# Optimization experiments

Hardware: AMD Instinct MI355X
Metric: run time of the kernel (lower is better)

Reference implementation:

```python
"""Hybrid autoregressive decoder trunk, DEPTH layers, all mixers causal.

Even layers: one combined input projection feeds two parallel head groups,
  A = LongNet-style dilated sliding-window attention (mixture of three (window, dilation)
      patterns combined by softmax denominators), and
  B = PoolFormer-style multi-scale trailing pooling (windows 2/4/8/16, pool minus token),
  each multiplied by its own SiLU gate path, concatenated, one output projection.
Odd layers: one combined input projection feeds
  C = chunked gMLP spatial gating unit (causal 128x128 position mixing per head group), and
  D = S5 complex-diagonal MIMO state-space layer (ZOH, associative scan) with GLU,
  each multiplied by a SiLU gate path, concatenated, one output projection.
Every layer: pre-RMSNorm mixer sub-layer, residual; pre-RMSNorm 4-head cross-attention
into the memory tokens, residual. Final RMSNorm.

Inputs:  x (BATCH, SEQ, D_MODEL), mem (BATCH, MEM_LEN, D_MODEL), per-layer parameters.
Output:  (BATCH, SEQ, D_MODEL).
"""
import math
import jax, jax.numpy as jnp
from jax import lax

D_MODEL = 1024
BATCH = 8
SEQ = 2048
DEPTH = 4

MEM_LEN = 256
EXPAND = 2
MIX_WIDTH = EXPAND * D_MODEL
A_WIDTH = MIX_WIDTH // 2
A_HEAD_DIM = 64
A_HEADS = A_WIDTH // A_HEAD_DIM
A_PATTERNS = ((128, 1), (512, 4), (2048, 16))
A_BLOCK = 128
B_WIDTH = MIX_WIDTH - A_WIDTH
POOL_WINDOWS = (2, 4, 8, 16)
B_GROUP = B_WIDTH // len(POOL_WINDOWS)
C_WIDTH = D_MODEL
C_CHUNK = 128
C_GROUPS = 4
C_GROUP_DIM = C_WIDTH // C_GROUPS
D_WIDTH = D_MODEL // 2
S5_GROUP_DIM = 16
S5_GROUPS = D_WIDTH // S5_GROUP_DIM
S5_STATE = 64
X_HEADS = 4
X_HEAD_DIM = D_MODEL // X_HEADS
N_EVEN = (DEPTH + 1) // 2
N_ODD = DEPTH // 2
EPS = 1e-6
NEG = -1e30


def rms_norm(x, g):
    xf = x.astype(jnp.float32)
    y = xf * lax.rsqrt(jnp.mean(xf * xf, axis=-1, keepdims=True) + EPS)
    return (y * g.astype(jnp.float32)).astype(x.dtype)


def _dilated_pattern(q, k, v, window, dilation):
    '''One (window, dilation) pattern: query t attends to t, t-d, t-2d, ..., t-window.
    Keys are gathered by stride: positions with equal residue mod d form a dilated
    sequence in which the window is window//d; that sequence is swept in banded blocks.
    q, k, v: (B, S, H, dh). Returns normalised output (B, S, H, dh) and log-sum-exp (B, S, H).'''
    b, s, h, dh = q.shape
    d = dilation
    L = s // d
    w = window // d
    nb = -(-L // A_BLOCK)
    lp = nb * A_BLOCK
    n = b * d

    def to_dilated(t):
        t = t.reshape(b, L, d, h, dh).transpose(0, 2, 1, 3, 4).reshape(n, L, h, dh)
        return jnp.pad(t, ((0, 0), (0, lp - L), (0, 0), (0, 0)))

    def band(t):
        tp = jnp.pad(t, ((0, 0), (A_BLOCK, 0), (0, 0), (0, 0))).reshape(n, nb + 1, A_BLOCK, h, dh)
        return jnp.concatenate([tp[:, :-1], tp[:, 1:]], axis=2)

    qb = to_dilated(q).reshape(n, nb, A_BLOCK, h, dh)
    kb = band(to_dilated(k))
    vb = band(to_dilated(v))
    i = jnp.arange(A_BLOCK)[:, None]
    j = jnp.arange(2 * A_BLOCK)[None, :]
    dist = i + A_BLOCK - j
    blk = jnp.arange(nb)[:, None, None]
    valid = (dist >= 0) & (dist <= w) & ((j >= A_BLOCK) | (blk > 0))
    sc = jnp.einsum('nbihd,nbjhd->nbhij', qb, kb, preferred_element_type=jnp.float32)
    sc = jnp.where(valid[None, :, None], sc, NEG)
    m = jnp.max(sc, axis=-1, keepdims=True)
    p = jnp.exp(sc - m)
    den = jnp.sum(p, axis=-1, keepdims=True)
    o = jnp.einsum('nbhij,nbjhd->nbihd', (p / den).astype(v.dtype), vb)
    lse = (m + jnp.log(den))[..., 0].transpose(0, 1, 3, 2)

    def from_dilated(t):
        rest = t.shape[3:]
        t = t.reshape((n, lp) + rest)[:, :L]
        return t.reshape((b, d, L) + rest).swapaxes(1, 2).reshape((b, s) + rest)

    return from_dilated(o), from_dilated(lse)


def dilated_attention(q, k, v):
    '''Mixture of dilated patterns, outputs weighted by their softmax denominators.'''
    outs, lses = zip(*[_dilated_pattern(q, k, v, w, d) for (w, d) in A_PATTERNS])
    wts = jax.nn.softmax(jnp.stack(lses, axis=0), axis=0)
    o = jnp.sum(jnp.stack(outs, axis=0).astype(jnp.float32) * wts[..., None], axis=0)
    return o.astype(q.dtype)


def multiscale_pool(v, pool_w, pool_scale):
    '''Causal trailing-mean pooling per channel group (cumulative-sum form), minus the token,
    then per-group linear map and per-channel scale. v: (B, S, B_WIDTH).'''
    b, s, _ = v.shape
    vf = v.astype(jnp.float32)
    c0 = jnp.pad(jnp.cumsum(vf, axis=1), ((0, 0), (1, 0), (0, 0)))
    pos = jnp.arange(1, s + 1, dtype=jnp.float32)[None, :, None]
    groups = []
    for g, w in enumerate(POOL_WINDOWS):
        sl = slice(g * B_GROUP, (g + 1) * B_GROUP)
        cg = c0[..., sl]
        lower = jnp.pad(cg, ((0, 0), (w - 1, 0), (0, 0)))[:, :s]
        mean = (cg[:, 1:] - lower) / jnp.minimum(pos, float(w))
        groups.append(mean - vf[..., sl])
    pooled = jnp.stack(groups, axis=2).astype(v.dtype)
    mixed = jnp.einsum('bsgc,gcd->bsgd', pooled, pool_w).reshape(b, s, B_WIDTH)
    return mixed * pool_scale


def spatial_gating(u, v, ln_g, ln_b, w_s, b_s):
    '''gMLP spatial gating within chunks of C_CHUNK positions: u * (W_s LN(v) + b),
    W_s causal (lower-triangular incl. diagonal), one per head group.'''
    b, s, _ = u.shape
    vf = v.astype(jnp.float32)
    mu = jnp.mean(vf, axis=-1, keepdims=True)
    var = jnp.mean(jnp.square(vf - mu), axis=-1, keepdims=True)
    vn = ((vf - mu) * lax.rsqrt(var + EPS) * ln_g.astype(jnp.float32) + ln_b.astype(jnp.float32)).astype(v.dtype)
    nc = s // C_CHUNK
    vc = vn.reshape(b, nc, C_CHUNK, C_GROUPS, C_GROUP_DIM)
    mask = jnp.tril(jnp.ones((C_CHUNK, C_CHUNK), dtype=bool))
    w = jnp.where(mask[None], w_s, jnp.zeros_like(w_s))
    mixed = jnp.einsum('gij,bnjgc->bnigc', w, vc) + b_s.T[None, None, :, :, None]
    return u * mixed.reshape(b, s, C_WIDTH)


def _ssm_combine(e1, e2):
    a1r, a1i, b1r, b1i = e1
    a2r, a2i, b2r, b2i = e2
    return (a2r * a1r - a2i * a1i,
            a2r * a1i + a2i * a1r,
            a2r * b1r - a2i * b1i + b2r,
            a2r * b1i + a2i * b1r + b2i)


def s5_ssm(u, a_re, a_im, log_dt, b_re, b_im, c_re, c_im, d_skip, w1, w2):
    '''S5 layer: per channel group (16 channels) one 64-dim complex diagonal state,
    ZOH discretisation, associative scan over positions, y = Re(C h) + D u, GELU, GLU.'''
    bsz, s, _ = u.shape
    f32 = jnp.float32
    uf = u.astype(f32).reshape(bsz, s, S5_GROUPS, S5_GROUP_DIM)
    ar, ai = a_re.astype(f32), a_im.astype(f32)
    dt = jnp.exp(log_dt.astype(f32))[:, None]
    mag = jnp.exp(dt * ar)
    abar_re = mag * jnp.cos(dt * ai)
    abar_im = mag * jnp.sin(dt * ai)
    nr, ni = abar_re - 1.0, abar_im
    inv = 1.0 / (ar * ar + ai * ai)
    coef_re = (nr * ar + ni * ai) * inv
    coef_im = (ni * ar - nr * ai) * inv
    br, bi = b_re.astype(f32), b_im.astype(f32)
    bbar_re = coef_re[..., None] * br - coef_im[..., None] * bi
    bbar_im = coef_re[..., None] * bi + coef_im[..., None] * br
    bu_re = jnp.einsum('bsgh,gph->bsgp', uf, bbar_re)
    bu_im = jnp.einsum('bsgh,gph->bsgp', uf, bbar_im)
    shape_a = (1, s, S5_GROUPS, S5_STATE)
    a_seq_re = jnp.broadcast_to(abar_re[None, None], shape_a)
    a_seq_im = jnp.broadcast_to(abar_im[None, None], shape_a)
    _, _, h_re, h_im = lax.associative_scan(_ssm_combine, (a_seq_re, a_seq_im, bu_re, bu_im), axis=1)
    y = (jnp.einsum('bsgp,ghp->bsgh', h_re, c_re.astype(f32))
         - jnp.einsum('bsgp,ghp->bsgh', h_im, c_im.astype(f32))
         + d_skip.astype(f32).reshape(S5_GROUPS, S5_GROUP_DIM) * uf)
    y = jax.nn.gelu(y.reshape(bsz, s, D_WIDTH)).astype(u.dtype)
    return (y @ w1) * jax.nn.sigmoid(y @ w2)


def memory_cross_attention(h, mem_n, w_q, w_kv, w_o):
    b, s, _ = h.shape
    m = mem_n.shape[1]
    q = (h @ w_q).reshape(b, s, X_HEADS, X_HEAD_DIM)
    kv = (mem_n @ w_kv).reshape(b, m, 2, X_HEADS, X_HEAD_DIM)
    k, v = kv[:, :, 0], kv[:, :, 1]
    sc = jnp.einsum('bshd,bmhd->bhsm', q, k, preferred_element_type=jnp.float32) * (X_HEAD_DIM ** -0.5)
    p = jax.nn.softmax(sc, axis=-1).astype(v.dtype)
    o = jnp.einsum('bhsm,bmhd->bshd', p, v).reshape(b, s, D_MODEL)
    return o @ w_o


def setup_inputs(seed: int = 0) -> dict:
    key = jax.random.key(seed)
    ks = iter(jax.random.split(key, 40))

    def nrm(shape, scale):
        return scale * jax.random.normal(next(ks), shape, jnp.float32)

    def gain(shape):
        return 1.0 + nrm(shape, 0.05)

    return {
        'x': nrm((BATCH, SEQ, D_MODEL), 1.0),
        'mem': nrm((BATCH, MEM_LEN, D_MODEL), 1.0),
        'norm_ab': gain((N_EVEN, D_MODEL)),
        'w_in_ab': nrm((N_EVEN, D_MODEL, 4 * A_WIDTH + 2 * B_WIDTH), D_MODEL ** -0.5),
        'pool_w': nrm((N_EVEN, len(POOL_WINDOWS), B_GROUP, B_GROUP), B_GROUP ** -0.5),
        'pool_scale': gain((N_EVEN, B_WIDTH)),
        'w_out_ab': nrm((N_EVEN, A_WIDTH + B_WIDTH, D_MODEL), (A_WIDTH + B_WIDTH) ** -0.5),
        'norm_cd': gain((N_ODD, D_MODEL)),
        'w_in_cd': nrm((N_ODD, D_MODEL, 3 * C_WIDTH + 2 * D_WIDTH), D_MODEL ** -0.5),
        'sgu_ln_g': gain((N_ODD, C_WIDTH)),
        'sgu_ln_b': nrm((N_ODD, C_WIDTH), 0.02),
        'sgu_w': nrm((N_ODD, C_GROUPS, C_CHUNK, C_CHUNK), C_CHUNK ** -0.5),
        'sgu_b': gain((N_ODD, C_GROUPS, C_CHUNK)),
        's5_a_re': -0.5 + nrm((N_ODD, S5_GROUPS, S5_STATE), 0.01),
        's5_a_im': jnp.pi * jnp.arange(S5_STATE, dtype=jnp.float32)[None, None, :] + nrm((N_ODD, S5_GROUPS, S5_STATE), 0.01),
        's5_log_dt': jax.random.uniform(next(ks), (N_ODD, S5_GROUPS), jnp.float32, math.log(1e-3), math.log(1e-1)),
        's5_b_re': nrm((N_ODD, S5_GROUPS, S5_STATE, S5_GROUP_DIM), (2 * S5_GROUP_DIM) ** -0.5),
        's5_b_im': nrm((N_ODD, S5_GROUPS, S5_STATE, S5_GROUP_DIM), (2 * S5_GROUP_DIM) ** -0.5),
        's5_c_re': nrm((N_ODD, S5_GROUPS, S5_GROUP_DIM, S5_STATE), S5_STATE ** -0.5),
        's5_c_im': nrm((N_ODD, S5_GROUPS, S5_GROUP_DIM, S5_STATE), S5_STATE ** -0.5),
        's5_d': nrm((N_ODD, D_WIDTH), 1.0),
        'glu_w1': nrm((N_ODD, D_WIDTH, D_WIDTH), D_WIDTH ** -0.5),
        'glu_w2': nrm((N_ODD, D_WIDTH, D_WIDTH), D_WIDTH ** -0.5),
        'w_out_cd': nrm((N_ODD, C_WIDTH + D_WIDTH, D_MODEL), (C_WIDTH + D_WIDTH) ** -0.5),
        'norm_x': gain((DEPTH, D_MODEL)),
        'w_xq': nrm((DEPTH, D_MODEL, D_MODEL), D_MODEL ** -0.5),
        'w_xkv': nrm((DEPTH, D_MODEL, 2 * D_MODEL), D_MODEL ** -0.5),
        'w_xo': nrm((DEPTH, D_MODEL, D_MODEL), D_MODEL ** -0.5),
        'mem_norm': gain((D_MODEL,)),
        'final_norm': gain((D_MODEL,)),
    }


def reference(x, mem, norm_ab, w_in_ab, pool_w, pool_scale, w_out_ab,
              norm_cd, w_in_cd, sgu_ln_g, sgu_ln_b, sgu_w, sgu_b,
              s5_a_re, s5_a_im, s5_log_dt, s5_b_re, s5_b_im, s5_c_re, s5_c_im, s5_d,
              glu_w1, glu_w2, w_out_cd, norm_x, w_xq, w_xkv, w_xo, mem_norm, final_norm):
    b, s, _ = x.shape
    mem_n = rms_norm(mem, mem_norm)
    for layer in range(DEPTH):
        i = layer // 2
        if layer % 2 == 0:
            hn = rms_norm(x, norm_ab[i])
            z = hn @ w_in_ab[i]
            q, k, v, g_a, v_b, g_b = jnp.split(
                z, [A_WIDTH, 2 * A_WIDTH, 3 * A_WIDTH, 4 * A_WIDTH, 4 * A_WIDTH + B_WIDTH], axis=-1)
            q = q.reshape(b, s, A_HEADS, A_HEAD_DIM) * (A_HEAD_DIM ** -0.5)
            k = k.reshape(b, s, A_HEADS, A_HEAD_DIM)
            v = v.reshape(b, s, A_HEADS, A_HEAD_DIM)
            a_out = dilated_attention(q, k, v).reshape(b, s, A_WIDTH) * jax.nn.silu(g_a)
            b_out = multiscale_pool(v_b, pool_w[i], pool_scale[i]) * jax.nn.silu(g_b)
            y = jnp.concatenate([a_out, b_out], axis=-1) @ w_out_ab[i]
        else:
            hn = rms_norm(x, norm_cd[i])
            z = hn @ w_in_cd[i]
            u_c, v_c, g_c, x_d, g_d = jnp.split(
                z, [C_WIDTH, 2 * C_WIDTH, 3 * C_WIDTH, 3 * C_WIDTH + D_WIDTH], axis=-1)
            c_out = spatial_gating(u_c, v_c, sgu_ln_g[i], sgu_ln_b[i], sgu_w[i], sgu_b[i]) * jax.nn.silu(g_c)
            d_out = s5_ssm(x_d, s5_a_re[i], s5_a_im[i], s5_log_dt[i], s5_b_re[i], s5_b_im[i],
                           s5_c_re[i], s5_c_im[i], s5_d[i], glu_w1[i], glu_w2[i]) * jax.nn.silu(g_d)
            y = jnp.concatenate([c_out, d_out], axis=-1) @ w_out_cd[i]
        x = x + y
        x = x + memory_cross_attention(rms_norm(x, norm_x[layer]), mem_n, w_xq[layer], w_xkv[layer], w_xo[layer])
    return rms_norm(x, final_norm)
```

## Files before the change

### kernel.hip

```cpp
#include <hip/hip_runtime.h>
#include <hip/hip_cooperative_groups.h>
#include <cstdio>
#include <cstdint>
namespace cg = cooperative_groups;

typedef unsigned short bf16_t;
typedef float f32x4 __attribute__((ext_vector_type(4)));
typedef unsigned u32x4 __attribute__((ext_vector_type(4)));
typedef unsigned u32x2 __attribute__((ext_vector_type(2)));

constexpr int BATCH = 8, SEQ = 2048, DM = 1024, M = BATCH * SEQ, MEML = 256, MM = BATCH * MEML;
constexpr float EPS = 1e-6f;
constexpr int NT = 512;
constexpr int LDS_BYTES = 147456;

constexpr size_t MiB = 1u << 20;
constexpr size_t WS_RS = 1 * MiB;
constexpr size_t WS_LNS = 2 * MiB;
constexpr size_t WS_SGUW = 3 * MiB;
constexpr size_t WS_XB = 8 * MiB;
constexpr size_t WS_B0 = 40 * MiB, WS_B1 = 72 * MiB, WS_B2 = 104 * MiB, WS_B3 = 136 * MiB;
constexpr size_t WS_KVX = 168 * MiB;
constexpr size_t WS_VTX = 184 * MiB;
constexpr int WIN_LD = 1088;
constexpr size_t WS_WIN = 200 * MiB;
constexpr size_t WS_WUT = 248 * MiB;
constexpr size_t WS_WOAB = 216 * MiB;
constexpr size_t WS_WOCD = 224 * MiB;
constexpr size_t WS_WXQ = 230 * MiB;
constexpr size_t WS_WXO = 238 * MiB;
constexpr size_t WS_GLU = 246 * MiB;
constexpr size_t WS_END = 253 * MiB;
constexpr size_t WS_WKVT = WS_B0;
constexpr size_t WS_MEMNB = WS_B1;
constexpr size_t WS_PWT = WS_B2;
constexpr size_t WS_WVB = WS_B2 + 2 * MiB;

struct Params { const float* in[30]; float* out; unsigned char* ws; };

#define GAS __attribute__((address_space(1)))
template <class T> __device__ __forceinline__ T gld(const void* p) { return *(const GAS T*)p; }
template <class T> __device__ __forceinline__ void gst(void* p, T v) { *(GAS T*)p = v; }
#ifndef WT_STORES
#define WT_STORES 1
#endif
__device__ __forceinline__ void wst8(void* base, size_t off, u32x2 v) {
#if WT_STORES
    const __amdgpu_buffer_rsrc_t r = __builtin_amdgcn_make_buffer_rsrc(base, (short)0, 0x7fffffff, 0x00020000);
    __builtin_amdgcn_raw_buffer_store_b64(v, r, (unsigned)off, 0, 16);
#else
    *(GAS u32x2*)((unsigned char*)base + off) = v;
#endif
}
__device__ __forceinline__ void wst4(void* base, size_t off, float v) {
    const __amdgpu_buffer_rsrc_t r = __builtin_amdgcn_make_buffer_rsrc(base, (short)0, 0x7fffffff, 0x00020000);
    __builtin_amdgcn_raw_buffer_store_b32(__float_as_uint(v), r, (unsigned)off, 0, 16);
}
__device__ __forceinline__ void wst16(void* base, size_t off, u32x4 v) {
#if WT_STORES
    const __amdgpu_buffer_rsrc_t r = __builtin_amdgcn_make_buffer_rsrc(base, (short)0, 0x7fffffff, 0x00020000);
    __builtin_amdgcn_raw_buffer_store_b128(v, r, (unsigned)off, 0, 16);
#else
    *(GAS u32x4*)((unsigned char*)base + off) = v;
#endif
}
__device__ __forceinline__ void st16(void* base, size_t off, u32x4 v, const bool wt) { if (wt) wst16(base, off, v); else *(GAS u32x4*)((unsigned char*)base + off) = v; }
__device__ __forceinline__ int tid_l() { int t = threadIdx.x; asm volatile("" : "+v"(t)); return t; }
__device__ __forceinline__ int bid_l() { int b = blockIdx.x; asm volatile("" : "+s"(b)); return b; }
__device__ __forceinline__ float quad_rows_sum(float v) {
    { const auto r = __builtin_amdgcn_permlane16_swap(__float_as_uint(v), __float_as_uint(v), false, false); v = __uint_as_float(r[0]) + __uint_as_float(r[1]); }
    { const auto r = __builtin_amdgcn_permlane32_swap(__float_as_uint(v), __float_as_uint(v), false, false); v = __uint_as_float(r[0]) + __uint_as_float(r[1]); }
    return v;
}
__device__ __forceinline__ float quad_rows_max(float v) {
    { const auto r = __builtin_amdgcn_permlane16_swap(__float_as_uint(v), __float_as_uint(v), false, false); v = fmaxf(__uint_as_float(r[0]), __uint_as_float(r[1])); }
    { const auto r = __builtin_amdgcn_permlane32_swap(__float_as_uint(v), __float_as_uint(v), false, false); v = fmaxf(__uint_as_float(r[0]), __uint_as_float(r[1])); }
    return v;
}
__device__ __forceinline__ float bf2f(bf16_t v) { return __uint_as_float(((unsigned)v) << 16); }
__device__ __forceinline__ bf16_t f2bf(float f) { unsigned u = __float_as_uint(f); u += 0x7fffu + ((u >> 16) & 1u); return (bf16_t)(u >> 16); }
__device__ __forceinline__ float wave_sum(float v) {
#pragma unroll
    for (int o = 1; o < 64; o <<= 1) v += __shfl_xor(v, o);
    return v;
}
__device__ __forceinline__ float wave_max(float v) {
#pragma unroll
    for (int o = 1; o < 64; o <<= 1) v = fmaxf(v, __shfl_xor(v, o));
    return v;
}
__device__ __forceinline__ float half_sum32(float v) {
#pragma unroll
    for (int o = 1; o < 32; o <<= 1) v += __shfl_xor(v, o);
    return v;
}
__device__ __forceinline__ float silu_f(float x) { return x / (1.0f + expf(-x)); }
__device__ __forceinline__ float sigmoid_f(float x) { return 1.0f / (1.0f + expf(-x)); }
__device__ __forceinline__ float gelu_tanh_f(float x) { return 0.5f * x * (1.0f + tanhf(0.7978845608028654f * (x + 0.044715f * x * x * x))); }
__device__ __forceinline__ float rstd_of(const float* RS, int row) { return rsqrtf(((gld<float>(RS + row) + gld<float>(RS + M + row)) + (gld<float>(RS + 2 * M + row) + gld<float>(RS + 3 * M + row))) * (1.0f / DM) + EPS); }
__device__ __forceinline__ float fsilu(float x) { return x * __builtin_amdgcn_rcpf(1.0f + __builtin_amdgcn_exp2f(-1.4426950408889634f * x)); }
__device__ __forceinline__ float fsigmoid(float x) { return __builtin_amdgcn_rcpf(1.0f + __builtin_amdgcn_exp2f(-1.4426950408889634f * x)); }
typedef float cvt_f32x2 __attribute__((ext_vector_type(2)));
typedef __bf16 cvt_bf16x2 __attribute__((ext_vector_type(2)));
__device__ __forceinline__ unsigned cvt_pk_bf16(float lo, float hi) { const cvt_f32x2 v = {lo, hi}; return __builtin_bit_cast(unsigned, __builtin_convertvector(v, cvt_bf16x2)); }
__device__ __forceinline__ float bflo(unsigned w) { return __uint_as_float(w << 16); }
__device__ __forceinline__ float bfhi(unsigned w) { return __uint_as_float(w & 0xffff0000u); }

__device__ __forceinline__ void conv_job(unsigned char* lds, const float* src, int ldn, int n0, int Nrows, int K, bf16_t* dst, const float* rs, float scale, int& tc, int ldd = 0, const bool wt = true) {
    if (ldd == 0) ldd = K;
    const int tid = tid_l(), lane = tid & 63, wid = tid >> 6;
    float* T = (float*)lds + wid * (64 * 65);
    const int nnt = Nrows / 64, ntile = (K / 64) * nnt, gw = blockIdx.x * (NT / 64) + wid, ngw = gridDim.x * (NT / 64);
    const int r4 = lane >> 4, c16 = lane & 15;
    for (int t = ((gw - tc) % ngw + ngw) % ngw; t < ntile; t += ngw) {
        const int kt = t / nnt, nt = t % nnt, k0 = kt * 64, nn0 = nt * 64;
        f32x4 v[16];
#pragma unroll
        for (int i = 0; i < 16; ++i) v[i] = gld<f32x4>(src + (size_t)(k0 + r4 + 4 * i) * ldn + n0 + nn0 + 4 * c16);
#pragma unroll
        for (int i = 0; i < 16; ++i) { const int kk = r4 + 4 * i; const float sc = rs ? scale * gld<float>(rs + k0 + kk) : scale; float* tp = T + kk * 65 + 4 * c16;
            tp[0] = v[i].x * sc; tp[1] = v[i].y * sc; tp[2] = v[i].z * sc; tp[3] = v[i].w * sc; }
        __builtin_amdgcn_wave_barrier();
#pragma unroll
        for (int j = 0; j < 8; ++j) { const int nn = (lane >> 3) + 8 * j, kc = (lane & 7) * 8; const float* tp = T + kc * 65 + nn; u32x4 o;
            o.x = cvt_pk_bf16(tp[0], tp[65]); o.y = cvt_pk_bf16(tp[2 * 65], tp[3 * 65]); o.z = cvt_pk_bf16(tp[4 * 65], tp[5 * 65]); o.w = cvt_pk_bf16(tp[6 * 65], tp[7 * 65]);
            st16(dst, ((size_t)(nn0 + nn) * ldd + k0 + kc) * 2, o, wt); }
        __builtin_amdgcn_wave_barrier();
    }
    tc += ntile;
}

__device__ __forceinline__ void conv_inproj(unsigned char* lds, const Params& p, int l, int& tc, const bool wt = true) {
    unsigned char* wsl = p.ws; asm volatile("" : "+s"(wsl));
    bf16_t* W = (bf16_t*)(wsl + WS_WIN);
    const int i = l >> 1;
    if ((l & 1) == 0) {
        const float* src = p.in[3] + (size_t)i * 1024 * 6144; const float* g = p.in[2] + i * 1024;
        conv_job(lds, src, 6144, 0, 1024, 1024, W, g, 0.125f * 1.4426950408889634f, tc, WIN_LD, wt);
        conv_job(lds, src, 6144, 1024, 3072, 1024, W + (size_t)1024 * WIN_LD, g, 1.0f, tc, WIN_LD, wt);
        conv_job(lds, src, 6144, 5120, 1024, 1024, W + (size_t)4096 * WIN_LD, g, 1.0f, tc, WIN_LD, wt);
    } else {
        const float* src = p.in[8] + (size_t)i * 1024 * 4096; const float* g = p.in[7] + i * 1024;
        conv_job(lds, src, 4096, 0, 4096, 1024, W, g, 1.0f, tc, WIN_LD, wt);
    }
}

template <class Epi>
__device__ __forceinline__ void ngemm(unsigned char* lds, const bf16_t* A1, const bf16_t* A2, int K1, int lda, const bf16_t* Bt, int Mrows, int N, int K, const Epi& E) {
    float* As = (float*)lds;
    float* Bs = As + 32 * 68;
    const int tid = tid_l(), tx = tid & 31, ty = tid >> 5;
    const int ntm = Mrows / 64, ntn = N / 256;
    for (int tile = blockIdx.x; tile < ntm * ntn; tile += gridDim.x) {
        const int tm = tile % ntm, tn = tile / ntm;
        float acc[4][8];
#pragma unroll
        for (int r = 0; r < 4; ++r)
#pragma unroll
            for (int j = 0; j < 8; ++j) acc[r][j] = 0.f;
        for (int k0 = 0; k0 < K; k0 += 32) {
            { const int r = tid >> 3, kc = (tid & 7) * 4;
              const bf16_t* ap = (k0 < K1) ? (A1 + (size_t)(tm * 64 + r) * lda + k0 + kc) : (A2 + (size_t)(tm * 64 + r) * lda + (k0 - K1) + kc);
              const u32x2 w = *(const u32x2*)ap;
              As[(kc + 0) * 68 + r] = __uint_as_float(w.x << 16); As[(kc + 1) * 68 + r] = __uint_as_float(w.x & 0xffff0000u);
              As[(kc + 2) * 68 + r] = __uint_as_float(w.y << 16); As[(kc + 3) * 68 + r] = __uint_as_float(w.y & 0xffff0000u); }
            { const int n = tid >> 1, kc = (tid & 1) * 16;
              const bf16_t* bp = Bt + (size_t)(tn * 256 + n) * K + k0 + kc;
#pragma unroll
              for (int h = 0; h < 2; ++h) { const u32x4 w = *(const u32x4*)(bp + 8 * h); const int kk = kc + 8 * h;
                  Bs[(kk + 0) * 260 + n] = __uint_as_float(w.x << 16); Bs[(kk + 1) * 260 + n] = __uint_as_float(w.x & 0xffff0000u);
                  Bs[(kk + 2) * 260 + n] = __uint_as_float(w.y << 16); Bs[(kk + 3) * 260 + n] = __uint_as_float(w.y & 0xffff0000u);
                  Bs[(kk + 4) * 260 + n] = __uint_as_float(w.z << 16); Bs[(kk + 5) * 260 + n] = __uint_as_float(w.z & 0xffff0000u);
                  Bs[(kk + 6) * 260 + n] = __uint_as_float(w.w << 16); Bs[(kk + 7) * 260 + n] = __uint_as_float(w.w & 0xffff0000u); } }
            __syncthreads();
#pragma unroll 8
            for (int k = 0; k < 32; ++k) {
                const f32x4 a = *(const f32x4*)(As + k * 68 + ty * 4);
                float b[8];
#pragma unroll
                for (int j = 0; j < 8; ++j) b[j] = Bs[k * 260 + tx + 32 * j];
#pragma unroll
                for (int j = 0; j < 8; ++j) { acc[0][j] += a.x * b[j]; acc[1][j] += a.y * b[j]; acc[2][j] += a.z * b[j]; acc[3][j] += a.w * b[j]; }
            }
            __syncthreads();
        }
#pragma unroll
        for (int r = 0; r < 4; ++r) E.row(tm * 64 + ty * 4 + r, tn * 256 + tx, acc[r]);
    }
}

namespace pg8 {
#define PG8_LAS __attribute__((address_space(3)))
typedef short bf16x8 __attribute__((ext_vector_type(8)));
constexpr int BM = 256, BK = 64, HALF = 128, HTB = HALF * BK * 2, STAGE_BYTES = 8 * HTB, NXCD = 8, WGM = 8;
__host__ __device__ __forceinline__ int lds_byte(int r, int c) { const int st = (r >> 4) * 2 + (c >> 5), rr = r & 15, cc = c & 31, ob = rr * 64 + cc * 2; return st * 1024 + (ob ^ (((ob >> 9) & 1) << 5)); }
__host__ __device__ __forceinline__ void stage_rc(int b, int& R, int& C) { const int st = b / 1024, sb = b % 1024, swz = sb ^ (((sb >> 9) & 1) << 5); R = (st >> 1) * 16 + swz / 64; C = (st & 1) * 32 + (swz % 64) / 2; }
__host__ __device__ __forceinline__ int perm32(int rho) { const int n = rho >> 4, i = rho & 15; return 8 * (i >> 2) + 4 * n + (i & 3); }
struct Unit { int pm, pn; };
struct Gemm { const bf16_t* A1; const bf16_t* A2; int nt1; int lda; const bf16_t* Bt; int M, N, K; int a_grp, a_skip, b_grp, b_skip; int vG, vc; int ldb; const bf16_t* Bt2; int nsplit; };
struct StaticOrder {
    int nM, nN, nwg, G, c;
    __device__ void init(int M_, int N_, int G_, int c_) { nM = M_ / BM; nN = N_ / BM; nwg = nM * nN; G = G_; c = c_; }
    __device__ bool next(int i, Unit& u) const {
        const long L = (long)i * G + c; if (L >= nwg) return false;
        int wgid = (int)L; { const int q = nwg / NXCD, r = nwg % NXCD, xcd = wgid % NXCD, off = wgid / NXCD; wgid = (xcd < r ? xcd * (q + 1) : r * (q + 1) + (xcd - r) * q) + off; }
        const int nig = WGM * nN, gid = wgid / nig, fm = gid * WGM, gsz = (nM - fm) < WGM ? (nM - fm) : WGM;
        u.pm = fm + ((wgid % nig) % gsz); u.pn = (wgid % nig) / gsz; return true;
    }
};
__device__ __forceinline__ int static_unit(int M_, int N_, int G, int c, int i) {
    const int nM = M_ / BM, nN = N_ / BM, nwg = nM * nN; const long L = (long)i * G + c; if (L >= nwg) return -1;
    int wgid = (int)L; { const int q = nwg / NXCD, r = nwg % NXCD, xcd = wgid % NXCD, off = wgid / NXCD; wgid = (xcd < r ? xcd * (q + 1) : r * (q + 1) + (xcd - r) * q) + off; }
    const int nig = WGM * nN, gid = wgid / nig, fm = gid * WGM, gsz = (nM - fm) < WGM ? (nM - fm) : WGM;
    return (fm + ((wgid % nig) % gsz)) * 65536 + (wgid % nig) / gsz;
}
template <class Epi, bool TAIL = true>
__device__ __forceinline__ void gemm_phase(PG8_LAS unsigned char* lds, const Gemm g, const Epi& E) {
    const int tid = tid_l(), wid = __builtin_amdgcn_readfirstlane(tid >> 6), lane = tid & 63, wr = wid >> 2, wc = wid & 3, fr = lane & 15, fq = lane >> 4;
    if (g.vG > 0 && g.vc < 0) return;
    StaticOrder S; S.init(g.M, g.N, g.vG > 0 ? g.vG : (int)gridDim.x, g.vG > 0 ? g.vc : bid_l());
    const int K = g.K, nt = K / BK, nt1 = g.nt1;
    unsigned voffA[2], voffB[2];
#pragma unroll
    for (int i = 0; i < 2; ++i) { int R, C; stage_rc(tid * 16 + i * 8192, R, C); const int Rb = (R & ~31) + perm32(R & 31);
        voffA[i] = (unsigned)(R * g.lda + C) * 2u; voffB[i] = (unsigned)(Rb * g.ldb + C) * 2u; }
    const size_t kstep = (size_t)(BK * 2);
    const size_t hstepA = (size_t)HALF * g.lda * 2, tstepA = 2 * hstepA;
    const size_t hstepB = (size_t)HALF * g.ldb * 2, tstepB = 2 * hstepB;
    const unsigned ldsw = (unsigned)wid * 1024u;
    const int aoff = lds_byte(wr * 64 + fr, fq * 8), boff = lds_byte(wc * 32 + fr, fq * 8);
#define PG8_SA(b, h) (((b) * 2 + (h)) * HTB)
#define PG8_SB(b, h) ((4 + (b) * 2 + (h)) * HTB)
#define PG8_STAGE(bufoff, gbase, voff) do { _Pragma("unroll") for (int _i = 0; _i < 2; ++_i) \
        __builtin_amdgcn_global_load_lds((const unsigned*)((const char*)(gbase) + (voff)[_i]), (PG8_LAS unsigned*)(lds + (bufoff) + ldsw + _i * 8192), 16, 0, 0); } while (0)
#define PG8_LDA(dst, b, h) do { _Pragma("unroll") for (int m = 0; m < 4; ++m) _Pragma("unroll") for (int k = 0; k < 2; ++k) dst[m][k] = *(const PG8_LAS bf16x8*)(lds + PG8_SA(b, h) + aoff + m * 2048 + k * 1024); } while (0)
#define PG8_LDB(dst, b, h) do { _Pragma("unroll") for (int n = 0; n < 2; ++n) _Pragma("unroll") for (int k = 0; k < 2; ++k) dst[n][k] = *(const PG8_LAS bf16x8*)(lds + PG8_SB(b, h) + boff + n * 2048 + k * 1024); } while (0)
#define PG8_MMA(ai, bj, At, Bt) do { __builtin_amdgcn_s_setprio(1); _Pragma("unroll") for (int m = 0; m < 4; ++m) _Pragma("unroll") for (int n = 0; n < 2; ++n) _Pragma("unroll") for (int k = 0; k < 2; ++k) \
        acc[ai][bj][m][n] = __builtin_amdgcn_mfma_f32_16x16x32_bf16(Bt[n][k], At[m][k], acc[ai][bj][m][n], 0, 0, 0); __builtin_amdgcn_s_setprio(0); } while (0)
#define PG8_WAIT_V(n) asm volatile("s_waitcnt vmcnt(" #n ")" ::: "memory")
#define PG8_WAIT_L(n) asm volatile("s_waitcnt lgkmcnt(" #n ")" ::: "memory")
#define PG8_BAR __builtin_amdgcn_s_barrier()
#define PG8_SCHED __builtin_amdgcn_sched_barrier(0)
    Unit cur, nxt; int ui = 0;
    if (!S.next(0, cur)) return;
    PG8_LAS float* rtab = (PG8_LAS float*)(lds + 139264);
    if constexpr (Epi::HAS_ROWSCALE) {
        Unit tu;
        for (int i = 0; i < 4 && S.next(i, tu); ++i) if (tid < 256) rtab[i * 256 + tid] = E.row_scale(tu.pm * 256 + tid);
        asm volatile("s_waitcnt vmcnt(0) lgkmcnt(0)" ::: "memory"); __builtin_amdgcn_s_barrier();
    }
    f32x4 acc[2][2][4][2];
#pragma unroll
    for (int a = 0; a < 2; ++a)
#pragma unroll
        for (int b = 0; b < 2; ++b)
#pragma unroll
            for (int m = 0; m < 4; ++m)
#pragma unroll
                for (int n = 0; n < 2; ++n) acc[a][b][m][n] = (f32x4){0.f, 0.f, 0.f, 0.f};
    bf16x8 At[4][2], B0[2][2], B1[2][2];
#define PG8_TA(pm_) ((size_t)((pm_) + ((pm_) / g.a_grp) * g.a_skip) * tstepA)
#define PG8_TB(pn_) ((size_t)((pn_) + ((pn_) / g.b_grp) * g.b_skip) * tstepB)
#define PG8_BP(pn_) ((pn_) < g.nsplit ? (const char*)g.Bt + PG8_TB(pn_) : (const char*)g.Bt2 + PG8_TB((pn_) - g.nsplit))
    const char* cA1 = (const char*)g.A1 + PG8_TA(cur.pm); const char* cA2 = (const char*)g.A2 + PG8_TA(cur.pm) - (size_t)nt1 * kstep; const char* cB = PG8_BP(cur.pn);
    PG8_STAGE(PG8_SB(0, 0), cB, voffB); PG8_STAGE(PG8_SB(0, 1), cB + hstepB, voffB); PG8_STAGE(PG8_SA(0, 0), cA1, voffA); PG8_STAGE(PG8_SA(0, 1), cA1 + hstepA, voffA);
    if (wr == 1) PG8_BAR;
    PG8_WAIT_V(2); PG8_BAR;
    PG8_STAGE(PG8_SB(1, 0), cB + kstep, voffB); PG8_STAGE(PG8_SA(1, 0), cA1 + kstep, voffA); PG8_STAGE(PG8_SB(1, 1), cB + hstepB + kstep, voffB);
    PG8_WAIT_V(6); PG8_BAR;
    for (;;) {
        const bool has_next = S.next(ui + 1, nxt);
        const char* nA1 = has_next ? (const char*)g.A1 + PG8_TA(nxt.pm) : cA1; const char* nA2 = has_next ? (const char*)g.A2 + PG8_TA(nxt.pm) - (size_t)nt1 * kstep : cA2;
        const char* nB = has_next ? PG8_BP(nxt.pn) : cB;
        for (int t = 0; t < nt; t += 2) {
            const bool last = (t == nt - 2);
            const char* a1 = ((t + 1 < nt1) ? cA1 : cA2) + (size_t)(t + 1) * kstep;
            const char* a2 = last ? nA1 : ((t + 2 < nt1) ? cA1 : cA2) + (size_t)(t + 2) * kstep; const char* b2 = last ? nB : cB + (size_t)(t + 2) * kstep;
            const char* a3 = a2 + kstep; const char* b3 = b2 + kstep;
            const bool tail = TAIL && last && !has_next;
            PG8_LDB(B0, 0, 0); PG8_LDB(B1, 0, 1); PG8_SCHED; PG8_LDA(At, 0, 0); PG8_STAGE(PG8_SA(1, 1), a1 + hstepA, voffA);
            PG8_WAIT_V(8); PG8_WAIT_L(0); PG8_BAR; PG8_MMA(0, 0, At, B0); PG8_MMA(0, 1, At, B1); PG8_BAR; PG8_SCHED;
            PG8_LDA(At, 0, 1);
            if (!tail) { PG8_STAGE(PG8_SB(0, 0), b2, voffB); PG8_STAGE(PG8_SB(0, 1), b2 + hstepB, voffB); PG8_STAGE(PG8_SA(0, 0), a2, voffA); PG8_WAIT_V(8); } else { PG8_WAIT_V(2); }
            PG8_WAIT_L(0); PG8_BAR; PG8_MMA(1, 0, At, B0); PG8_MMA(1, 1, At, B1); PG8_BAR; PG8_SCHED;
            PG8_LDB(B0, 1, 0); PG8_LDB(B1, 1, 1); PG8_SCHED; PG8_LDA(At, 1, 0);
            if (!tail) { PG8_STAGE(PG8_SA(0, 1), a2 + hstepA, voffA); PG8_WAIT_V(8); } else { PG8_WAIT_V(0); }
            PG8_WAIT_L(0); PG8_BAR; PG8_MMA(0, 0, At, B0); PG8_MMA(0, 1, At, B1); PG8_BAR; PG8_SCHED;
            PG8_LDA(At, 1, 1);
            if (!tail) { PG8_STAGE(PG8_SB(1, 0), b3, voffB); PG8_STAGE(PG8_SB(1, 1), b3 + hstepB, voffB); PG8_STAGE(PG8_SA(1, 0), a3, voffA); PG8_WAIT_V(8); }
            PG8_WAIT_L(0); PG8_BAR; PG8_MMA(1, 0, At, B0); PG8_MMA(1, 1, At, B1); PG8_BAR; PG8_SCHED;
        }
        if (wr == 0) PG8_BAR;
#ifndef EPI_REP
#define EPI_REP 1
#endif
        if constexpr (Epi::MUTATES) { E.mut(acc, cur, wr, wc, fr, fq); }
        else if constexpr (Epi::HAS_ROWSCALE) { E.scaled(acc, cur, wr, wc, fr, fq, ui < 4 ? rtab + ui * 256 : (PG8_LAS float*)nullptr, !has_next); }
        else if constexpr (Epi::HAS_FUSED) { if (has_next) E(acc, cur, wr, wc, fr, fq); } else { E(acc, cur, wr, wc, fr, fq); if constexpr (Epi::IDEMPOTENT && EPI_REP > 1) { int er_ = 1; asm volatile("" : "+s"(er_)); if (er_) E(acc, cur, wr, wc, fr, fq); } }
        if (!has_next) break;
#pragma unroll
        for (int a = 0; a < 2; ++a)
#pragma unroll
            for (int b = 0; b < 2; ++b)
#pragma unroll
                for (int m = 0; m < 4; ++m)
#pragma unroll
                    for (int n = 0; n < 2; ++n) acc[a][b][m][n] = (f32x4){0.f, 0.f, 0.f, 0.f};
        cur = nxt; cA1 = nA1; cA2 = nA2; cB = nB; ++ui;
        if (wr == 1) PG8_BAR;
    }
    PG8_WAIT_V(0);
    PG8_BAR;
    if constexpr (Epi::HAS_FUSED) E.fused(acc, cur, wr, wc, fr, fq, lds);
#undef PG8_TA
#undef PG8_TB
#undef PG8_BP
#undef PG8_SA
#undef PG8_SB
#undef PG8_STAGE
#undef PG8_LDA
#undef PG8_LDB
#undef PG8_MMA
#undef PG8_WAIT_V
#undef PG8_WAIT_L
#undef PG8_BAR
#undef PG8_SCHED
}
}
typedef f32x4 AccT[2][2][4][2];

__device__ __forceinline__ u32x4 pack8(const f32x4 a, const f32x4 b) { u32x4 w; w.x = cvt_pk_bf16(a.x, a.y); w.y = cvt_pk_bf16(a.z, a.w); w.z = cvt_pk_bf16(b.x, b.y); w.w = cvt_pk_bf16(b.z, b.w); return w; }
struct EpiProj {
    static constexpr bool MUTATES = false;
    static constexpr bool HAS_ROWSCALE = true;
    static constexpr bool IDEMPOTENT = true;
    static constexpr bool HAS_FUSED = false;
    bf16_t* dst0; size_t seg_stride; const float* RS; unsigned silu_bits; float* LNS; int lns_seg; int use_rstd; int pitch; unsigned char* scr; unsigned hm_bits = 0u; bf16_t* seg0 = nullptr;
    __device__ __forceinline__ void row(int row, int colbase, float (&v)[8]) const {
        const float rs = use_rstd ? rstd_of(RS, row) : 1.0f;
        float s0 = 0.f, q0 = 0.f;
#pragma unroll
        for (int j = 0; j < 8; ++j) {
            const int col = colbase + 32 * j, seg = col >> 10, c = col & 1023;
            float x = v[j] * rs;
            s0 += x; q0 += x * x;
            if ((silu_bits >> (2 * seg + (c >> 9))) & 1u) x = silu_f(x);
            dst0[(size_t)seg * seg_stride + (((hm_bits >> seg) & 1u) ? ((size_t)(((row >> 11) * 16 + (c >> 6)) * 2048 + (row & 2047)) * 64 + (c & 63)) : ((size_t)row * pitch + c))] = f2bf(x);
        }
        if (LNS) {
            const int seg = colbase >> 10;
            if (seg == lns_seg) {
                s0 = half_sum32(s0); q0 = half_sum32(q0);
                if ((threadIdx.x & 31) == 0) { const int slot = (colbase & 1023) >> 8; LNS[(size_t)slot * M + row] = s0; LNS[(size_t)(4 + slot) * M + row] = q0; }
            }
        }
    }
    __device__ __forceinline__ float row_scale(int row) const { return use_rstd ? rstd_of(RS, row) : 1.0f; }
    __device__ __forceinline__ void operator()(const AccT& acc, const pg8::Unit& u, int wr, int wc, int fr, int fq) const { scaled(acc, u, wr, wc, fr, fq, (PG8_LAS float*)nullptr, true); }
    __device__ __forceinline__ void scaled(const AccT& acc, const pg8::Unit& u, int wr, int wc, int fr, int fq, PG8_LAS float* rtab, const bool wt) const {
        const int colt = u.pn * 256, seg = colt >> 10, cb = (colt & 1023) + wc * 32 + 8 * fq, row0 = u.pm * 256 + wr * 64 + fr;
        bf16_t* base = (seg == 0 && seg0) ? seg0 : dst0 + (size_t)seg * seg_stride;
        const bool st = (LNS != nullptr) && (seg == lns_seg);
        const bool act = (silu_bits >> (2 * seg + ((colt & 1023) >> 9))) & 1u;
        const bool hm = (hm_bits >> seg) & 1u;
        PG8_LAS float* P = (PG8_LAS float*)scr;
#pragma unroll
        for (int ai = 0; ai < 2; ++ai)
#pragma unroll
            for (int m = 0; m < 4; ++m) {
                const int row = row0 + ai * 128 + m * 16; const float rs = rtab ? rtab[ai * 128 + wr * 64 + m * 16 + fr] : row_scale(row);
                float s = 0.f, q = 0.f;
#pragma unroll
                for (int bj = 0; bj < 2; ++bj) {
                    f32x4 v0 = acc[ai][bj][m][0] * rs, v1 = acc[ai][bj][m][1] * rs;
                    if (st) { s += (v0.x + v0.y) + (v0.z + v0.w) + (v1.x + v1.y) + (v1.z + v1.w);
                              q += (v0.x * v0.x + v0.y * v0.y) + (v0.z * v0.z + v0.w * v0.w) + (v1.x * v1.x + v1.y * v1.y) + (v1.z * v1.z + v1.w * v1.w); }
                    if (act) { v0.x = fsilu(v0.x); v0.y = fsilu(v0.y); v0.z = fsilu(v0.z); v0.w = fsilu(v0.w); v1.x = fsilu(v1.x); v1.y = fsilu(v1.y); v1.z = fsilu(v1.z); v1.w = fsilu(v1.w); }
                    { const int c_ = cb + 128 * bj; const size_t off_ = hm ? ((size_t)(((row >> 11) * 16 + (c_ >> 6)) * 2048 + (row & 2047)) * 64 + (c_ & 63)) : ((size_t)row * pitch + c_);
                      if (wt) wst16(base, off_ * 2, pack8(v0, v1)); else gst<u32x4>((unsigned char*)base + off_ * 2, pack8(v0, v1)); }
                }
                if (st) { s = quad_rows_sum(s); q = quad_rows_sum(q);
                          if (fq == 0) { const int rl = ai * 128 + wr * 64 + m * 16 + fr; P[(rl * 4 + wc) * 2] = s; P[(rl * 4 + wc) * 2 + 1] = q; } }
            }
        if (st) {
            asm volatile("s_waitcnt lgkmcnt(0)" ::: "memory"); __builtin_amdgcn_s_barrier(); asm volatile("" ::: "memory");
            const int t = (wr * 4 + wc) * 64 + fr + 16 * fq;
            if (t < 256) { const float s = (P[(t * 4 + 0) * 2] + P[(t * 4 + 1) * 2]) + (P[(t * 4 + 2) * 2] + P[(t * 4 + 3) * 2]);
                           const float q = (P[(t * 4 + 0) * 2 + 1] + P[(t * 4 + 1) * 2 + 1]) + (P[(t * 4 + 2) * 2 + 1] + P[(t * 4 + 3) * 2 + 1]);
                           const int slot = (colt & 1023) >> 8; gst<float>(LNS + (size_t)slot * M + u.pm * 256 + t, s); gst<float>(LNS + (size_t)(4 + slot) * M + u.pm * 256 + t, q); }
        }
    }
};
struct EpiKV {
    static constexpr bool MUTATES = false;
    static constexpr bool HAS_ROWSCALE = false;
    static constexpr bool IDEMPOTENT = true;
    static constexpr bool HAS_FUSED = false;
    bf16_t* dst;
    __device__ __forceinline__ void row(int row, int colbase, float (&v)[8]) const {
#pragma unroll
        for (int j = 0; j < 8; ++j) { const int col = colbase + 32 * j; dst[(size_t)(col >> 11) * MM * 2048 + (size_t)row * 2048 + (col & 2047)] = f2bf(v[j]); }
    }
    __device__ __forceinline__ void operator()(const AccT& acc, const pg8::Unit& u, int wr, int wc, int fr, int fq) const {
        const int l = u.pn >> 3, cb = (u.pn & 7) * 256 + wc * 32 + 8 * fq, row0 = u.pm * 256 + wr * 64 + fr;
        bf16_t* base = dst + (size_t)l * MM * 2048;
#pragma unroll
        for (int ai = 0; ai < 2; ++ai)
#pragma unroll
            for (int m = 0; m < 4; ++m) { const int row = row0 + ai * 128 + m * 16;
#pragma unroll
                for (int bj = 0; bj < 2; ++bj) *(u32x4*)(base + (size_t)row * 2048 + cb + 128 * bj) = pack8(acc[ai][bj][m][0], acc[ai][bj][m][1]); }
    }
};
struct EpiGateA {
    static constexpr bool MUTATES = false;
    static constexpr bool HAS_ROWSCALE = false;
    static constexpr bool IDEMPOTENT = false;
    static constexpr bool HAS_FUSED = false;
    bf16_t* A0; const float* RS; int dry; bool wt = true;
    __device__ __forceinline__ void row(int row, int colbase, float (&v)[8]) const {
        const float rs = rstd_of(RS, row);
#pragma unroll
        for (int j = 0; j < 8; ++j) { bf16_t* q = A0 + (size_t)row * 1024 + colbase + 32 * j; *q = f2bf(bf2f(*q) * silu_f(v[j] * rs)); }
    }
    __device__ __forceinline__ void operator()(const AccT& acc, const pg8::Unit& u, int wr, int wc, int fr, int fq) const {
        const int cb = u.pn * 256 + wc * 32 + 8 * fq, row0 = u.pm * 256 + wr * 64 + fr;
#pragma unroll
        for (int ai = 0; ai < 2; ++ai) {
            float rsv[4]; u32x4 av[4][2];
#pragma unroll
            for (int m = 0; m < 4; ++m) { const int row = row0 + ai * 128 + m * 16; rsv[m] = rstd_of(RS, row);
#pragma unroll
                for (int bj = 0; bj < 2; ++bj) av[m][bj] = gld<u32x4>(A0 + (size_t)row * 1024 + cb + 128 * bj); }
#pragma unroll
            for (int m = 0; m < 4; ++m) {
                const int row = row0 + ai * 128 + m * 16; const float rs = rsv[m];
#pragma unroll
                for (int bj = 0; bj < 2; ++bj) {
                    f32x4 g0 = acc[ai][bj][m][0] * rs, g1 = acc[ai][bj][m][1] * rs;
                    g0.x = fsilu(g0.x); g0.y = fsilu(g0.y); g0.z = fsilu(g0.z); g0.w = fsilu(g0.w); g1.x = fsilu(g1.x); g1.y = fsilu(g1.y); g1.z = fsilu(g1.z); g1.w = fsilu(g1.w);
                    const size_t off = (size_t)row * 1024 + cb + 128 * bj;
                    const u32x4 a = av[m][bj];
                    const f32x4 o0 = (f32x4){bflo(a.x) * g0.x, bfhi(a.x) * g0.y, bflo(a.y) * g0.z, bfhi(a.y) * g0.w}, o1 = (f32x4){bflo(a.z) * g1.x, bfhi(a.z) * g1.y, bflo(a.w) * g1.z, bfhi(a.w) * g1.w};
                    if (!dry) st16(A0, off * 2, pack8(o0, o1), wt);
                }
            }
        }
    }
};
__device__ __forceinline__ float poolop(const bf16_t* U, int row, int c) {
    const int w = 2 << (c >> 8), t = row & (SEQ - 1), n = (t + 1 < w) ? (t + 1) : w;
    float s = 0.f;
    for (int i = 0; i < n; ++i) s += bf2f(U[(size_t)(row - i) * 1024 + c]);
    return s / (float)n - bf2f(U[(size_t)row * 1024 + c]);
}
struct EpiGateB {
    static constexpr bool MUTATES = false;
    static constexpr bool HAS_ROWSCALE = false;
    static constexpr bool IDEMPOTENT = false;
    static constexpr bool HAS_FUSED = true;
    bf16_t* A1; const bf16_t* U; const float* RS; int dry;
    __device__ __forceinline__ void row(int row, int colbase, float (&v)[8]) const {
        const float rs = rstd_of(RS, row);
#pragma unroll
        for (int j = 0; j < 8; ++j) { const int c = colbase + 32 * j; A1[(size_t)row * 1024 + c] = f2bf(poolop(U, row, c) * silu_f(v[j] * rs)); }
    }
    __device__ __forceinline__ void operator()(const AccT& acc, const pg8::Unit& u, int wr, int wc, int fr, int fq) const {
        const int cb = u.pn * 256 + wc * 32 + 8 * fq, row0 = u.pm * 256 + wr * 64 + fr, w = 2 << u.pn;
#pragma unroll
        for (int ai = 0; ai < 2; ++ai)
#pragma unroll
            for (int m = 0; m < 4; ++m) {
                const int row = row0 + ai * 128 + m * 16; const float rs = rstd_of(RS, row);
#pragma unroll
                for (int bj = 0; bj < 2; ++bj) {
                    f32x4 g0 = acc[ai][bj][m][0] * rs, g1 = acc[ai][bj][m][1] * rs;
                    g0.x = fsilu(g0.x); g0.y = fsilu(g0.y); g0.z = fsilu(g0.z); g0.w = fsilu(g0.w); g1.x = fsilu(g1.x); g1.y = fsilu(g1.y); g1.z = fsilu(g1.z); g1.w = fsilu(g1.w);
                    const size_t off = (size_t)row * 1024 + cb + 128 * bj;
                    const int t = row & (SEQ - 1), n = (t + 1 < w) ? (t + 1) : w;
                    const u32x4 c = gld<u32x4>(U + off);
                    f32x4 s0 = (f32x4){bflo(c.x), bfhi(c.x), bflo(c.y), bfhi(c.y)}, s1 = (f32x4){bflo(c.z), bfhi(c.z), bflo(c.w), bfhi(c.w)};
                    const f32x4 c0 = s0, c1 = s1;
                    for (int i = 1; i < w; ++i) if (i <= t) { const u32x4 a = gld<u32x4>(U + off - (size_t)i * 1024);
                        s0 += (f32x4){bflo(a.x), bfhi(a.x), bflo(a.y), bfhi(a.y)}; s1 += (f32x4){bflo(a.z), bfhi(a.z), bflo(a.w), bfhi(a.w)}; }
                    const float inv = 1.0f / (float)n;
                    if (!dry) wst16(A1, off * 2, pack8((s0 * inv - c0) * g0, (s1 * inv - c1) * g1));
                }
            }
    }
    __device__ __forceinline__ void fused(const AccT& acc, const pg8::Unit& u, int wr, int wc, int fr, int fq, PG8_LAS unsigned char* lds) const {
        const int R0 = u.pm * 256, C0 = u.pn * 256, w = 2 << u.pn, tid = (wr * 4 + wc) * 64 + fr + 16 * fq;
        const int tb = R0 & (SEQ - 1);
        float rsv[2][4];
#pragma unroll
        for (int ai = 0; ai < 2; ++ai)
#pragma unroll
            for (int m = 0; m < 4; ++m) rsv[ai][m] = rstd_of(RS, R0 + ai * 128 + wr * 64 + m * 16 + fr);
        for (int id = tid; id < 271 * 32; id += NT) { const int rl = id >> 5, ch = id & 31;
            if (rl >= 15 || tb != 0) *(PG8_LAS u32x4*)(lds + rl * 528 + ch * 16) = gld<u32x4>(U + (size_t)(R0 - 15 + rl) * 1024 + C0 + ch * 8); }
        asm volatile("s_waitcnt vmcnt(0) lgkmcnt(0)" ::: "memory"); __builtin_amdgcn_s_barrier(); asm volatile("" ::: "memory");
#pragma unroll
        for (int ai = 0; ai < 2; ++ai)
#pragma unroll
            for (int m = 0; m < 4; ++m) {
                const int rloc = ai * 128 + wr * 64 + m * 16 + fr, row = R0 + rloc; const float rs = rsv[ai][m];
                const int t = row & (SEQ - 1), n = (t + 1 < w) ? (t + 1) : w;
                const float inv = 1.0f / (float)n;
#pragma unroll
                for (int bj = 0; bj < 2; ++bj) {
                    f32x4 g0 = acc[ai][bj][m][0] * rs, g1 = acc[ai][bj][m][1] * rs;
                    g0.x = fsilu(g0.x); g0.y = fsilu(g0.y); g0.z = fsilu(g0.z); g0.w = fsilu(g0.w); g1.x = fsilu(g1.x); g1.y = fsilu(g1.y); g1.z = fsilu(g1.z); g1.w = fsilu(g1.w);
                    const PG8_LAS unsigned char* lp = lds + (15 + rloc) * 528 + (128 * bj + wc * 32 + 8 * fq) * 2;
                    const u32x4 c = *(const PG8_LAS u32x4*)lp;
                    f32x4 s0 = (f32x4){bflo(c.x), bfhi(c.x), bflo(c.y), bfhi(c.y)}, s1 = (f32x4){bflo(c.z), bfhi(c.z), bflo(c.w), bfhi(c.w)};
                    const f32x4 c0 = s0, c1 = s1;
                    for (int i = 1; i < n; ++i) { const u32x4 a = *(const PG8_LAS u32x4*)(lp - i * 528);
                        s0 += (f32x4){bflo(a.x), bfhi(a.x), bflo(a.y), bfhi(a.y)}; s1 += (f32x4){bflo(a.z), bfhi(a.z), bflo(a.w), bfhi(a.w)}; }
                    if (!dry) wst16(A1, ((size_t)row * 1024 + C0 + 128 * bj + wc * 32 + 8 * fq) * 2, pack8((s0 * inv - c0) * g0, (s1 * inv - c1) * g1));
                }
            }
    }
};
struct EpiGates {
    static constexpr bool MUTATES = false;
    static constexpr bool HAS_ROWSCALE = false;
    static constexpr bool IDEMPOTENT = false;
    static constexpr bool HAS_FUSED = true;
    EpiGateA ga; EpiGateB gb;
    __device__ __forceinline__ void row(int row, int colbase, float (&v)[8]) const { if (colbase < 1024) ga.row(row, colbase, v); else gb.row(row, colbase - 1024, v); }
    __device__ __forceinline__ void operator()(const AccT& acc, const pg8::Unit& u, int wr, int wc, int fr, int fq) const {
        if (u.pn < 4) { EpiGateA g2 = ga; g2.wt = false; g2(acc, u, wr, wc, fr, fq); }
        else { pg8::Unit v; v.pm = u.pm; v.pn = u.pn - 4; gb(acc, v, wr, wc, fr, fq); }
    }
    __device__ __forceinline__ void fused(const AccT& acc, const pg8::Unit& u, int wr, int wc, int fr, int fq, PG8_LAS unsigned char* lds) const {
        if (u.pn < 4) ga(acc, u, wr, wc, fr, fq);
        else { pg8::Unit v; v.pm = u.pm; v.pn = u.pn - 4; gb.fused(acc, v, wr, wc, fr, fq, lds); }
    }
};
struct EpiResid {
    static constexpr bool MUTATES = false;
    static constexpr bool HAS_ROWSCALE = false;
    static constexpr bool IDEMPOTENT = false;
    static constexpr bool HAS_FUSED = false;
    bf16_t* XB; float* RSn; unsigned char* scr; int dry; bool wt = true;
    __device__ __forceinline__ void row(int row, int colbase, float (&v)[8]) const {
        float q0 = 0.f;
#pragma unroll
        for (int j = 0; j < 8; ++j) { const int col = colbase + 32 * j; bf16_t* xp = XB + (size_t)row * 1024 + col; const float x = bf2f(*xp) + v[j]; *xp = f2bf(x); q0 += x * x; }
        q0 = half_sum32(q0);
        if ((threadIdx.x & 31) == 0) RSn[(size_t)(colbase >> 8) * M + row] = q0;
    }
    __device__ __forceinline__ void operator()(const AccT& acc, const pg8::Unit& u, int wr, int wc, int fr, int fq) const {
        const int cb = u.pn * 256 + wc * 32 + 8 * fq, row0 = u.pm * 256 + wr * 64 + fr;
        PG8_LAS float* P = (PG8_LAS float*)scr;
        u32x4 ov[2][4][2];
#pragma unroll
        for (int ai = 0; ai < 2; ++ai)
#pragma unroll
            for (int m = 0; m < 4; ++m)
#pragma unroll
                for (int bj = 0; bj < 2; ++bj) ov[ai][m][bj] = gld<u32x4>(XB + (size_t)(row0 + ai * 128 + m * 16) * 1024 + cb + 128 * bj);
#pragma unroll
        for (int ai = 0; ai < 2; ++ai)
#pragma unroll
            for (int m = 0; m < 4; ++m) {
                const int row = row0 + ai * 128 + m * 16; float q = 0.f;
#pragma unroll
                for (int bj = 0; bj < 2; ++bj) {
                    const u32x4 o = ov[ai][m][bj];
                    const f32x4 x0 = (f32x4){bflo(o.x), bfhi(o.x), bflo(o.y), bfhi(o.y)} + acc[ai][bj][m][0], x1 = (f32x4){bflo(o.z), bfhi(o.z), bflo(o.w), bfhi(o.w)} + acc[ai][bj][m][1];
                    if (!dry) st16(XB, ((size_t)row * 1024 + cb + 128 * bj) * 2, pack8(x0, x1), wt);
                    q += (x0.x * x0.x + x0.y * x0.y) + (x0.z * x0.z + x0.w * x0.w) + (x1.x * x1.x + x1.y * x1.y) + (x1.z * x1.z + x1.w * x1.w);
                }
                q = quad_rows_sum(q);
                if (fq == 0) P[(ai * 128 + wr * 64 + m * 16 + fr) * 4 + wc] = q;
            }
        asm volatile("s_waitcnt lgkmcnt(0)" ::: "memory"); __builtin_amdgcn_s_barrier(); asm volatile("" ::: "memory");
        const int t = (wr * 4 + wc) * 64 + fr + 16 * fq;
        if (t < 256 && !dry) wst4(RSn, ((size_t)u.pn * M + u.pm * 256 + t) * 4, (P[t * 4 + 0] + P[t * 4 + 1]) + (P[t * 4 + 2] + P[t * 4 + 3]));
    }
};
struct EpiGlu {
    static constexpr bool MUTATES = false;
    static constexpr bool HAS_ROWSCALE = false;
    static constexpr bool IDEMPOTENT = false;
    static constexpr bool HAS_FUSED = false;
    bf16_t* D; int dry;
    __device__ __forceinline__ void row(int row, int colbase, float (&v)[8]) const {
#pragma unroll
        for (int j = 0; j < 4; ++j) { const int c = (colbase >> 8) * 128 + (colbase & 255) + 32 * j; bf16_t* d = D + (size_t)row * 1024 + c;
            *d = f2bf(v[j] * sigmoid_f(v[j + 4]) * bf2f(*d)); }
    }
    __device__ __forceinline__ void operator()(const AccT& acc, const pg8::Unit& u, int wr, int wc, int fr, int fq) const {
        const int cb = u.pn * 128 + wc * 32 + 8 * fq, row0 = u.pm * 256 + wr * 64 + fr;
        u32x4 gv[2][4];
#pragma unroll
        for (int ai = 0; ai < 2; ++ai)
#pragma unroll
            for (int m = 0; m < 4; ++m) gv[ai][m] = gld<u32x4>(D + (size_t)(row0 + ai * 128 + m * 16) * 1024 + cb);
#pragma unroll
        for (int ai = 0; ai < 2; ++ai)
#pragma unroll
            for (int m = 0; m < 4; ++m) {
                const int row = row0 + ai * 128 + m * 16;
                const u32x4 g = gv[ai][m]; const f32x4 a0 = acc[ai][0][m][0], a1 = acc[ai][0][m][1], b0 = acc[ai][1][m][0], b1 = acc[ai][1][m][1];
                const f32x4 o0 = (f32x4){a0.x * fsigmoid(b0.x) * bflo(g.x), a0.y * fsigmoid(b0.y) * bfhi(g.x), a0.z * fsigmoid(b0.z) * bflo(g.y), a0.w * fsigmoid(b0.w) * bfhi(g.y)};
                const f32x4 o1 = (f32x4){a1.x * fsigmoid(b1.x) * bflo(g.z), a1.y * fsigmoid(b1.y) * bfhi(g.z), a1.z * fsigmoid(b1.z) * bflo(g.w), a1.w * fsigmoid(b1.w) * bfhi(g.w)};
                if (!dry) wst16(D, ((size_t)row * 1024 + cb) * 2, pack8(o0, o1));
            }
    }
};
struct EpiFold {
    static constexpr bool MUTATES = false;
    static constexpr bool HAS_ROWSCALE = false;
    static constexpr bool IDEMPOTENT = true;
    static constexpr bool HAS_FUSED = false;
    bf16_t* dst; const float* scale;
    __device__ __forceinline__ void row(int row, int colbase, float (&v)[8]) const {
#pragma unroll
        for (int j = 0; j < 8; ++j) dst[(size_t)row * WIN_LD + colbase + 32 * j] = f2bf(v[j] * scale[row]);
    }
    __device__ __forceinline__ void operator()(const AccT& acc, const pg8::Unit& u, int wr, int wc, int fr, int fq) const {
        const int cb = u.pn * 256 + wc * 32 + 8 * fq, row0 = u.pm * 256 + wr * 64 + fr;
#pragma unroll
        for (int ai = 0; ai < 2; ++ai)
#pragma unroll
            for (int m = 0; m < 4; ++m) { const int row = row0 + ai * 128 + m * 16; const float sc = gld<float>(scale + row);
#pragma unroll
                for (int bj = 0; bj < 2; ++bj) gst<u32x4>(dst + (size_t)row * WIN_LD + cb + 128 * bj, pack8(acc[ai][bj][m][0] * sc, acc[ai][bj][m][1] * sc)); }
    }
};
struct EpiSoftmaxP {
    static constexpr bool MUTATES = true;
    static constexpr bool HAS_ROWSCALE = false;
    static constexpr bool IDEMPOTENT = false;
    static constexpr bool HAS_FUSED = false;
    bf16_t* Pdst; const float* RSu; unsigned char* scr;
    __device__ __forceinline__ void row(int row, int colbase, float (&v)[8]) const { (void)row; (void)colbase; (void)v; }
    __device__ __forceinline__ void operator()(const AccT& acc, const pg8::Unit& u, int wr, int wc, int fr, int fq) const { (void)acc; (void)u; (void)wr; (void)wc; (void)fr; (void)fq; }
    __device__ __forceinline__ void mut(AccT& acc, const pg8::Unit& u, int wr, int wc, int fr, int fq) const {
        PG8_LAS float* P1 = (PG8_LAS float*)scr; PG8_LAS float* P2 = P1 + 1024; PG8_LAS float* R = P2 + 1024;
        { const int t = (wr * 4 + wc) * 64 + fr + 16 * fq;
          if (t < 256) R[t] = rsqrtf(((gld<float>(RSu + t) + gld<float>(RSu + (size_t)M + t)) + (gld<float>(RSu + (size_t)2 * M + t) + gld<float>(RSu + (size_t)3 * M + t))) * (1.0f / 1024.f) + EPS); }
#pragma unroll
        for (int ai = 0; ai < 2; ++ai)
#pragma unroll
            for (int m = 0; m < 4; ++m) { float mx = -3.0e38f;
#pragma unroll
                for (int bj = 0; bj < 2; ++bj)
#pragma unroll
                    for (int n = 0; n < 2; ++n) { const f32x4 x = acc[ai][bj][m][n]; mx = fmaxf(mx, fmaxf(fmaxf(x.x, x.y), fmaxf(x.z, x.w))); }
                mx = quad_rows_max(mx);
                if (fq == 0) P1[(ai * 128 + wr * 64 + m * 16 + fr) * 4 + wc] = mx; }
        asm volatile("s_waitcnt lgkmcnt(0)" ::: "memory"); __builtin_amdgcn_s_barrier(); asm volatile("" ::: "memory");
#pragma unroll
        for (int ai = 0; ai < 2; ++ai)
#pragma unroll
            for (int m = 0; m < 4; ++m) { const int rl = ai * 128 + wr * 64 + m * 16 + fr; const float rs = R[rl];
                const float mx = fmaxf(fmaxf(P1[rl * 4 + 0], P1[rl * 4 + 1]), fmaxf(P1[rl * 4 + 2], P1[rl * 4 + 3])); float sm = 0.f;
#pragma unroll
                for (int bj = 0; bj < 2; ++bj)
#pragma unroll
                    for (int n = 0; n < 2; ++n) { f32x4 x = acc[ai][bj][m][n];
                        x.x = __builtin_amdgcn_exp2f((x.x - mx) * rs); x.y = __builtin_amdgcn_exp2f((x.y - mx) * rs); x.z = __builtin_amdgcn_exp2f((x.z - mx) * rs); x.w = __builtin_amdgcn_exp2f((x.w - mx) * rs);
                        sm += (x.x + x.y) + (x.z + x.w); acc[ai][bj][m][n] = x; }
                sm = quad_rows_sum(sm);
                if (fq == 0) P2[rl * 4 + wc] = sm; }
        asm volatile("s_waitcnt lgkmcnt(0)" ::: "memory"); __builtin_amdgcn_s_barrier(); asm volatile("" ::: "memory");
        const int cb = u.pn * 256 + wc * 32 + 8 * fq;
#pragma unroll
        for (int ai = 0; ai < 2; ++ai)
#pragma unroll
            for (int m = 0; m < 4; ++m) { const int rl = ai * 128 + wr * 64 + m * 16 + fr;
                const float inv = 1.0f / ((P2[rl * 4 + 0] + P2[rl * 4 + 1]) + (P2[rl * 4 + 2] + P2[rl * 4 + 3]));
#pragma unroll
                for (int bj = 0; bj < 2; ++bj) wst16(Pdst, ((size_t)(u.pm * 256 + rl) * 1024 + cb + 128 * bj) * 2, pack8(acc[ai][bj][m][0] * inv, acc[ai][bj][m][1] * inv)); }
    }
};
struct EpiTile {
    static constexpr bool MUTATES = false;
    static constexpr bool HAS_ROWSCALE = false;
    static constexpr bool IDEMPOTENT = true;
    static constexpr bool HAS_FUSED = false;
    bf16_t* dst;
    __device__ __forceinline__ void row(int row, int colbase, float (&v)[8]) const {
#pragma unroll
        for (int j = 0; j < 8; ++j) dst[(size_t)row * 1024 + colbase + 32 * j] = f2bf(v[j]);
    }
    __device__ __forceinline__ void operator()(const AccT& acc, const pg8::Unit& u, int wr, int wc, int fr, int fq) const {
        const int cb = u.pn * 256 + wc * 32 + 8 * fq, row0 = u.pm * 256 + wr * 64 + fr;
#pragma unroll
        for (int ai = 0; ai < 2; ++ai)
#pragma unroll
            for (int m = 0; m < 4; ++m) { const int row = row0 + ai * 128 + m * 16;
#pragma unroll
                for (int bj = 0; bj < 2; ++bj) wst16(dst, ((size_t)row * 1024 + cb + 128 * bj) * 2, pack8(acc[ai][bj][m][0], acc[ai][bj][m][1])); }
    }
};
template <int FAST, class Epi, bool TAIL = true>
__device__ __forceinline__ void run_gemm(unsigned char* lds, const bf16_t* A1, const bf16_t* A2, int K1, const bf16_t* Bt, int Mrows, int N, int K, const Epi& E, int a_grp = 1 << 20, int a_skip = 0, int b_grp = 1 << 20, int b_skip = 0, int vG = 0, int vc = 0, int lda = 1024, int ldb = 0, const bf16_t* Bt2 = nullptr, int nsplit = 1 << 20) {
    if constexpr (FAST) { pg8::Gemm g{A1, A2, K1 / 64, lda, Bt, Mrows, N, K, a_grp, a_skip, b_grp, b_skip, vG, vc, ldb ? ldb : K, Bt2, nsplit}; pg8::gemm_phase<Epi, TAIL>((PG8_LAS unsigned char*)lds, g, E); }
    else ngemm(lds, A1, A2, K1, lda, Bt, Mrows, N, K, E);
}
__device__ __forceinline__ void zero_f32(float* p, int n) { for (int i = blockIdx.x * NT + tid_l(); i < n; i += gridDim.x * NT) p[i] = 0.f; }

__device__ __forceinline__ void init_rows(const Params& p) {
    unsigned char* wsl = p.ws; asm volatile("" : "+s"(wsl));
    const int tidl = tid_l(), lane = tidl & 63, gw = blockIdx.x * (NT / 64) + (tidl >> 6), ngw = gridDim.x * (NT / 64);
    float* RS = (float*)(wsl + WS_RS); bf16_t* XB = (bf16_t*)(wsl + WS_XB); bf16_t* MB = (bf16_t*)(wsl + WS_MEMNB);
    for (int row = gw; row < M; row += ngw) {
        const f32x4* xr = (const f32x4*)(p.in[0] + (size_t)row * DM) + lane; u32x2* xb = (u32x2*)(XB + (size_t)row * DM) + lane;
        float s = 0.f;
#pragma unroll
        for (int j = 0; j < 4; ++j) { const f32x4 v = gld<f32x4>(xr + 64 * j); s += v.x * v.x + v.y * v.y + v.z * v.z + v.w * v.w;
            u32x2 w; w.x = cvt_pk_bf16(v.x, v.y); w.y = cvt_pk_bf16(v.z, v.w); gst<u32x2>(XB + (size_t)row * DM + 4 * (lane + 64 * j), w); }
        s = wave_sum(s);
        if (lane < 4) RS[(size_t)lane * M + row] = (lane == 0) ? s : 0.f;
    }
    for (int row = gw; row < MM; row += ngw) {
        const f32x4* xr = (const f32x4*)(p.in[1] + (size_t)row * DM) + lane; const f32x4* gr = (const f32x4*)(p.in[28]) + lane; u32x2* xb = (u32x2*)(MB + (size_t)row * DM) + lane;
        f32x4 v[4]; float s = 0.f;
#pragma unroll
        for (int j = 0; j < 4; ++j) { v[j] = xr[64 * j]; s += v[j].x * v[j].x + v[j].y * v[j].y + v[j].z * v[j].z + v[j].w * v[j].w; }
        s = wave_sum(s); const float r = rsqrtf(s * (1.0f / DM) + EPS);
#pragma unroll
        for (int j = 0; j < 4; ++j) { const f32x4 g = gr[64 * j]; u32x2 w; w.x = (unsigned)f2bf(v[j].x * r * g.x) | ((unsigned)f2bf(v[j].y * r * g.y) << 16);
            w.y = (unsigned)f2bf(v[j].z * r * g.z) | ((unsigned)f2bf(v[j].w * r * g.w) << 16); xb[64 * j] = w; }
    }
}
__device__ __forceinline__ void cvt_wvb(const Params& p) {
    unsigned char* wsl = p.ws; asm volatile("" : "+s"(wsl));
    bf16_t* WVB = (bf16_t*)(wsl + WS_WVB);
    for (int e8 = blockIdx.x * NT + tid_l(); e8 < 2 * 4 * 1024 * 32; e8 += gridDim.x * NT) {
        const int c8 = e8 & 31, k = (e8 >> 5) & 1023, g = (e8 >> 15) & 3, i = e8 >> 17;
        const float* src = p.in[3] + (size_t)i * 1024 * 6144 + (size_t)k * 6144 + 4096 + g * 256 + 8 * c8; const float gn = p.in[2][i * 1024 + k];
        const f32x4 a = gld<f32x4>(src) * gn, c = gld<f32x4>(src + 4) * gn;
        wst16(WVB, (size_t)e8 * 16, pack8(a, c));
    }
}

__device__ __forceinline__ void cvt_wxqn(const Params& p) {
    unsigned char* wsl = p.ws; asm volatile("" : "+s"(wsl));
    bf16_t* W = (bf16_t*)(wsl + WS_WXQ);
    for (int e8 = blockIdx.x * NT + tid_l(); e8 < 4 * 1024 * 128; e8 += gridDim.x * NT) {
        const int i = (e8 >> 7) & 1023, l = e8 >> 17;
        const float* src = p.in[25] + (size_t)e8 * 8; const float gn = p.in[24][l * 1024 + i] * (0.0625f * 1.4426950408889634f);
        const f32x4 a = gld<f32x4>(src) * gn, c = gld<f32x4>(src + 4) * gn;
        wst16(W, (size_t)e8 * 16, pack8(a, c));
    }
}

__device__ __forceinline__ int dil_pos(int t, int s) { return (s < 129) ? (t - s) : (s < 258) ? (t - 4 * (s - 129)) : (t - 16 * (s - 258)); }
__device__ __forceinline__ void dil_attn_naive(const Params& p) {
    unsigned char* wsl = p.ws; asm volatile("" : "+s"(wsl));
    bf16_t* Q = (bf16_t*)(wsl + WS_B0); const bf16_t* Kb = (const bf16_t*)(wsl + WS_B1); const bf16_t* Vb = (const bf16_t*)(wsl + WS_B2);
    const int tidl = tid_l(), lane = tidl & 63, gw = blockIdx.x * (NT / 64) + (tidl >> 6), ngw = gridDim.x * (NT / 64);
    for (int item = gw; item < M * 16; item += ngw) {
        const int row = item >> 4, h = item & 15, t = row & (SEQ - 1), rowb = row - t;
        float q[64];
        { const u32x4* qp = (const u32x4*)(Q + (size_t)row * 1024 + h * 64);
#pragma unroll
          for (int i = 0; i < 8; ++i) { const u32x4 w = qp[i];
              q[8 * i + 0] = __uint_as_float(w.x << 16); q[8 * i + 1] = __uint_as_float(w.x & 0xffff0000u); q[8 * i + 2] = __uint_as_float(w.y << 16); q[8 * i + 3] = __uint_as_float(w.y & 0xffff0000u);
              q[8 * i + 4] = __uint_as_float(w.z << 16); q[8 * i + 5] = __uint_as_float(w.z & 0xffff0000u); q[8 * i + 6] = __uint_as_float(w.w << 16); q[8 * i + 7] = __uint_as_float(w.w & 0xffff0000u); } }
        float sc[7]; float mx = -3.0e38f;
#pragma unroll
        for (int i = 0; i < 7; ++i) {
            const int s = lane + 64 * i, pos = dil_pos(t, s); const bool valid = (s < 386) && (pos >= 0);
            float d = -3.0e38f;
            if (valid) { const u32x4* kp = (const u32x4*)(Kb + (size_t)(rowb + pos) * 1024 + h * 64); d = 0.f;
#pragma unroll
                for (int c = 0; c < 8; ++c) { const u32x4 w = kp[c];
                    d += q[8 * c + 0] * __uint_as_float(w.x << 16) + q[8 * c + 1] * __uint_as_float(w.x & 0xffff0000u) + q[8 * c + 2] * __uint_as_float(w.y << 16) + q[8 * c + 3] * __uint_as_float(w.y & 0xffff0000u)
                       + q[8 * c + 4] * __uint_as_float(w.z << 16) + q[8 * c + 5] * __uint_as_float(w.z & 0xffff0000u) + q[8 * c + 6] * __uint_as_float(w.w << 16) + q[8 * c + 7] * __uint_as_float(w.w & 0xffff0000u); } }
            sc[i] = d; mx = fmaxf(mx, d);
        }
        mx = wave_max(mx);
        float l = 0.f;
#pragma unroll
        for (int i = 0; i < 7; ++i) { const int s = lane + 64 * i, pos = dil_pos(t, s); const bool valid = (s < 386) && (pos >= 0); sc[i] = valid ? expf(sc[i] - mx) : 0.f; l += sc[i]; }
        l = wave_sum(l);
        float o = 0.f;
#pragma unroll
        for (int i = 0; i < 7; ++i) {
            for (int j = 0; j < 64; ++j) { const int s = 64 * i + j; if (s >= 386) break; const int pos = dil_pos(t, s); const float pj = __shfl(sc[i], j);
                if (pos >= 0) o += pj * bf2f(Vb[(size_t)(rowb + pos) * 1024 + h * 64 + lane]); }
        }
        Q[(size_t)row * 1024 + h * 64 + lane] = f2bf(o / l);
    }
}

typedef float f32x16 __attribute__((ext_vector_type(16)));
typedef short s16x8 __attribute__((ext_vector_type(8)));
typedef short s16x4 __attribute__((ext_vector_type(4)));
__device__ __forceinline__ void dil_tile(f32x16 (&oacc)[2], float& m, float& l, const s16x8 (&qf)[4], const u32x4 (&kk)[4], const u32x4 (&vv)[4], unsigned char* Vw, unsigned tr_base,
                                         int lane, int q, int h, int qpos, int kpb, bool need_mask) {
#pragma unroll
    for (int i2 = 0; i2 < 4; ++i2) *(u32x4*)(Vw + ((lane >> 3) + 8 * i2) * 144 + (lane & 7) * 16) = kk[i2];
    s16x8 kf[4];
#pragma unroll
    for (int ks = 0; ks < 4; ++ks) kf[ks] = *(const s16x8*)(Vw + q * 144 + (16 * ks + 8 * h) * 2);
    asm volatile("s_waitcnt lgkmcnt(0)" ::: "memory");
#pragma unroll
    for (int i2 = 0; i2 < 4; ++i2) *(u32x4*)(Vw + ((lane >> 3) + 8 * i2) * 192 + (lane & 7) * 16) = vv[i2];
    f32x16 sacc;
#pragma unroll
    for (int e = 0; e < 16; ++e) sacc[e] = 0.f;
#pragma unroll
    for (int ks = 0; ks < 4; ++ks) sacc = __builtin_amdgcn_mfma_f32_32x32x16_bf16(kf[ks], qf[ks], sacc, 0, 0, 0);
    if (need_mask) {
        const int hi = qpos - kpb - 4 * h, l1 = hi - 128, l2 = -(kpb + 4 * h), lo = l1 > l2 ? l1 : l2;
        const unsigned mhi = hi < 0 ? 0u : (hi >= 31 ? 0xffffffffu : ((2u << hi) - 1u));
        const unsigned mlo = lo <= 0 ? 0xffffffffu : (lo >= 32 ? 0u : (0xffffffffu << lo));
        const unsigned mk = mhi & mlo;
#pragma unroll
        for (int e = 0; e < 16; ++e) { const int c = (e & 3) + 8 * (e >> 2); const unsigned mm = (unsigned)(((int)(mk << (31 - c))) >> 31);
            sacc[e] = __uint_as_float((__float_as_uint(sacc[e]) & mm) | (0xff800000u & ~mm)); }
    }
    typedef float f32x2_ __attribute__((ext_vector_type(2)));
    f32x2_ t2[8];
    { const f32x2_ nm = (f32x2_){-m, -m};
#pragma unroll
      for (int e = 0; e < 8; ++e) t2[e] = (f32x2_){sacc[2 * e], sacc[2 * e + 1]} + nm; }
    float mt;
    { const float r0 = fmaxf(fmaxf(t2[0].x, t2[0].y), t2[1].x), r1 = fmaxf(fmaxf(t2[1].y, t2[2].x), t2[2].y), r2 = fmaxf(fmaxf(t2[3].x, t2[3].y), t2[4].x),
                  r3 = fmaxf(fmaxf(t2[4].y, t2[5].x), t2[5].y), r4 = fmaxf(fmaxf(t2[6].x, t2[6].y), t2[7].x);
      mt = fmaxf(fmaxf(fmaxf(r0, r1), r2), fmaxf(fmaxf(r3, r4), t2[7].y)); }
    { const auto rr = __builtin_amdgcn_permlane32_swap(__float_as_uint(mt), __float_as_uint(mt), false, false); mt = __builtin_amdgcn_fmed3f(__uint_as_float(rr[0]), __uint_as_float(rr[1]), INFINITY); }
    if (!__all(mt <= 8.0f)) {
        float ms;
        { float m4[4];
#pragma unroll
          for (int e = 0; e < 4; ++e) m4[e] = fmaxf(fmaxf(sacc[4 * e], sacc[4 * e + 1]), fmaxf(sacc[4 * e + 2], sacc[4 * e + 3]));
          ms = fmaxf(fmaxf(m4[0], m4[1]), fmaxf(m4[2], m4[3])); }
        { const auto rr = __builtin_amdgcn_permlane32_swap(__float_as_uint(ms), __float_as_uint(ms), false, false); ms = fmaxf(__uint_as_float(rr[0]), __uint_as_float(rr[1])); }
        const float mnew = fmaxf(m, ms), alpha = __builtin_amdgcn_exp2f(m - mnew); m = mnew; l *= alpha;
#pragma unroll
        for (int dt = 0; dt < 2; ++dt)
#pragma unroll
            for (int e = 0; e < 16; ++e) oacc[dt][e] *= alpha;
        const f32x2_ nm = (f32x2_){-m, -m};
#pragma unroll
        for (int e = 0; e < 8; ++e) t2[e] = (f32x2_){sacc[2 * e], sacc[2 * e + 1]} + nm;
    }
#pragma unroll
    for (int e = 0; e < 8; ++e) { sacc[2 * e] = __builtin_amdgcn_exp2f(t2[e].x); sacc[2 * e + 1] = __builtin_amdgcn_exp2f(t2[e].y); }
    float ps;
    { float s4[4];
#pragma unroll
      for (int e = 0; e < 4; ++e) s4[e] = (sacc[4 * e] + sacc[4 * e + 1]) + (sacc[4 * e + 2] + sacc[4 * e + 3]);
      ps = (s4[0] + s4[1]) + (s4[2] + s4[3]); }
    { const auto rr = __builtin_amdgcn_permlane32_swap(__float_as_uint(ps), __float_as_uint(ps), false, false); ps = __uint_as_float(rr[0]) + __uint_as_float(rr[1]); }
    l += ps;
    s16x8 pf[2];
#pragma unroll
    for (int s2 = 0; s2 < 2; ++s2) { u32x4 w; w.x = cvt_pk_bf16(sacc[8 * s2 + 0], sacc[8 * s2 + 1]); w.y = cvt_pk_bf16(sacc[8 * s2 + 2], sacc[8 * s2 + 3]);
        w.z = cvt_pk_bf16(sacc[8 * s2 + 4], sacc[8 * s2 + 5]); w.w = cvt_pk_bf16(sacc[8 * s2 + 6], sacc[8 * s2 + 7]); pf[s2] = __builtin_bit_cast(s16x8, w); }
    s16x4 t00, t01, t02, t03, t10, t11, t12, t13;
    asm volatile("ds_read_b64_tr_b16 %0, %8 offset:0\n\tds_read_b64_tr_b16 %1, %8 offset:1536\n\tds_read_b64_tr_b16 %2, %8 offset:3072\n\tds_read_b64_tr_b16 %3, %8 offset:4608\n\t"
                 "ds_read_b64_tr_b16 %4, %8 offset:64\n\tds_read_b64_tr_b16 %5, %8 offset:1600\n\tds_read_b64_tr_b16 %6, %8 offset:3136\n\tds_read_b64_tr_b16 %7, %8 offset:4672\n\ts_waitcnt lgkmcnt(0)"
                 : "=&v"(t00), "=&v"(t01), "=&v"(t02), "=&v"(t03), "=&v"(t10), "=&v"(t11), "=&v"(t12), "=&v"(t13) : "v"(tr_base) : "memory");
    oacc[0] = __builtin_amdgcn_mfma_f32_32x32x16_bf16(__builtin_shufflevector(t00, t01, 0, 1, 2, 3, 4, 5, 6, 7), pf[0], oacc[0], 0, 0, 0);
    oacc[1] = __builtin_amdgcn_mfma_f32_32x32x16_bf16(__builtin_shufflevector(t10, t11, 0, 1, 2, 3, 4, 5, 6, 7), pf[0], oacc[1], 0, 0, 0);
    oacc[0] = __builtin_amdgcn_mfma_f32_32x32x16_bf16(__builtin_shufflevector(t02, t03, 0, 1, 2, 3, 4, 5, 6, 7), pf[1], oacc[0], 0, 0, 0);
    oacc[1] = __builtin_amdgcn_mfma_f32_32x32x16_bf16(__builtin_shufflevector(t12, t13, 0, 1, 2, 3, 4, 5, 6, 7), pf[1], oacc[1], 0, 0, 0);
}
__device__ __forceinline__ void dil_attn_mfma(unsigned char* lds, const Params& p, const int dry) {
    unsigned char* wsl = p.ws; asm volatile("" : "+s"(wsl));
    const bf16_t* Qb = (const bf16_t*)p.out; const bf16_t* Kb = (const bf16_t*)(wsl + WS_B1); const bf16_t* Vb = (const bf16_t*)(wsl + WS_B2);
    bf16_t* Ob = (bf16_t*)(wsl + WS_B0);
    const int tid = tid_l(), lane = tid & 63, wid = tid >> 6, q = lane & 31, h = lane >> 5;
    unsigned char* OST = lds;
    float* MST = (float*)(lds + 65536); float* LST = (float*)(lds + 67584);
    unsigned char* Vw = lds + 69632 + wid * 6144;
    const unsigned tr_base = (unsigned)(size_t)Vw + (unsigned)((4 * h + ((lane & 15) >> 2)) * 192 + (16 * ((lane >> 4) & 1) + 4 * (lane & 3)) * 2);
    for (int uu = bid_l(); uu < 512; uu += gridDim.x) {
        const int u = uu & 255, b = u & 7, hd = (u >> 3) & 15, cb_ = u >> 7, c = (uu < 256) ? cb_ : 3 - cb_, rowb = b * SEQ, T0 = 512 * c;
        __syncthreads();
#pragma unroll 1
        for (int stage = 0; stage < 3; ++stage) {
#pragma unroll 1
            for (int g = 0; g < 2; ++g) {
                int dil, r, pos0, kp0, nkt;
                if (stage == 0) { dil = 1; r = 0; pos0 = T0 + 64 * wid + 32 * g; kp0 = pos0 - 128; nkt = 5; }
                else if (stage == 1) { dil = 4; r = wid >> 1; pos0 = 128 * c + 64 * (wid & 1) + 32 * g; kp0 = pos0 - 128; nkt = 5; }
                else { dil = 16; r = 2 * wid + g; pos0 = 32 * c; kp0 = 0; nkt = c + 1; }
                const int qpos = pos0 + q, qtok = dil * qpos + r, tau = qtok - T0;
                const int fsw = ((tau >> 2) ^ (tau >> 4)) & 15;
                s16x8 qf[4];
                { const bf16_t* qp = Qb + ((size_t)(b * 16 + hd) * 2048 + qtok) * 64 + 8 * h;
#pragma unroll
                  for (int ks = 0; ks < 4; ++ks) qf[ks] = gld<s16x8>(qp + 16 * ks); }
                f32x16 oacc[2]; float m = -1.0e30f, l = 0.f;
                if (stage == 0) {
#pragma unroll
                    for (int dt = 0; dt < 2; ++dt)
#pragma unroll
                        for (int e = 0; e < 16; ++e) oacc[dt][e] = 0.f;
                } else {
                    m = MST[tau]; l = LST[tau];
#pragma unroll
                    for (int dt = 0; dt < 2; ++dt)
#pragma unroll
                        for (int gg = 0; gg < 4; ++gg) { const u32x2 w = *(const u32x2*)(OST + tau * 128 + (((8 * dt + 2 * gg + h) ^ fsw) * 8));
                            oacc[dt][4 * gg + 0] = bflo(w.x); oacc[dt][4 * gg + 1] = bfhi(w.x); oacc[dt][4 * gg + 2] = bflo(w.y); oacc[dt][4 * gg + 3] = bfhi(w.y); }
                }
#define DIL_LOAD(KT, KK, VV) do { const int kpb_ = kp0 + 32 * (KT); \
                    _Pragma("unroll") for (int i2 = 0; i2 < 4; ++i2) { int kpos_ = kpb_ + (lane >> 3) + 8 * i2; if (kpos_ < 0) kpos_ = 0; \
                        const unsigned ro_ = (unsigned)(dil * kpos_ + r) * 64u; KK[i2] = gld<u32x4>(kbase + ro_); VV[i2] = gld<u32x4>(vbase + ro_); } } while (0)
                const bf16_t* kbase = Kb + (size_t)(b * 16 + hd) * 2048 * 64 + 8 * (lane & 7); const bf16_t* vbase = Vb + (size_t)(b * 16 + hd) * 2048 * 64 + 8 * (lane & 7);
                u32x4 kA[4], vA[4], kB[4], vB[4];
                DIL_LOAD(0, kA, vA);
#pragma unroll 1
                for (int kt = 0; kt < nkt; kt += 2) {
                    if (kt + 1 < nkt) DIL_LOAD(kt + 1, kB, vB);
                    dil_tile(oacc, m, l, qf, kA, vA, Vw, tr_base, lane, q, h, qpos, kp0 + 32 * kt, kt == 0 || kt == nkt - 1 || kp0 + 32 * kt < 0);
                    if (kt + 1 < nkt) {
                        if (kt + 2 < nkt) DIL_LOAD(kt + 2, kA, vA);
                        dil_tile(oacc, m, l, qf, kB, vB, Vw, tr_base, lane, q, h, qpos, kp0 + 32 * (kt + 1), kt + 1 == nkt - 1 || kp0 + 32 * (kt + 1) < 0);
                    }
                }
                if (stage < 2) {
                    if (h == 0) { MST[tau] = m; LST[tau] = l; }
#pragma unroll
                    for (int dt = 0; dt < 2; ++dt)
#pragma unroll
                        for (int gg = 0; gg < 4; ++gg) { u32x2 w; w.x = cvt_pk_bf16(oacc[dt][4 * gg + 0], oacc[dt][4 * gg + 1]); w.y = cvt_pk_bf16(oacc[dt][4 * gg + 2], oacc[dt][4 * gg + 3]);
                            *(u32x2*)(OST + tau * 128 + (((8 * dt + 2 * gg + h) ^ fsw) * 8)) = w; }
                } else if (!dry) {
                    const float inv = 1.0f / l;
                    bf16_t* op = Ob + (size_t)(rowb + qtok) * 1024 + hd * 64 + 4 * h;
#pragma unroll
                    for (int dt = 0; dt < 2; ++dt)
#pragma unroll
                        for (int gg = 0; gg < 4; ++gg) { u32x2 w; w.x = cvt_pk_bf16(oacc[dt][4 * gg + 0] * inv, oacc[dt][4 * gg + 1] * inv); w.y = cvt_pk_bf16(oacc[dt][4 * gg + 2] * inv, oacc[dt][4 * gg + 3] * inv);
                            gst<u32x2>(op + 32 * dt + 8 * gg, w); }
                }
            }
            __syncthreads();
        }
    }
}

__device__ __forceinline__ void xattn_naive(unsigned char* lds, const Params& p, int l) {
    unsigned char* wsl = p.ws; asm volatile("" : "+s"(wsl));
    const bf16_t* Qb = (const bf16_t*)(wsl + WS_B2); bf16_t* O = (bf16_t*)(wsl + WS_B3); const bf16_t* KV = (const bf16_t*)(wsl + WS_KVX) + (size_t)l * MM * 2048;
    const int tidl = tid_l(), lane = tidl & 63, wid = tidl >> 6, gw = blockIdx.x * (NT / 64) + wid, ngw = gridDim.x * (NT / 64);
    float* qs = (float*)lds + wid * 256;
    for (int item = gw; item < M * 4; item += ngw) {
        const int row = item >> 2, h = item & 3, b = row >> 11;
        { const u32x2 w = *((const u32x2*)(Qb + (size_t)row * 1024 + h * 256) + lane);
          qs[4 * lane + 0] = __uint_as_float(w.x << 16); qs[4 * lane + 1] = __uint_as_float(w.x & 0xffff0000u); qs[4 * lane + 2] = __uint_as_float(w.y << 16); qs[4 * lane + 3] = __uint_as_float(w.y & 0xffff0000u); }
        __builtin_amdgcn_wave_barrier();
        float sc[4]; float mx = -3.0e38f;
#pragma unroll
        for (int i = 0; i < 4; ++i) { const int key = lane + 64 * i; const u32x4* kp = (const u32x4*)(KV + (size_t)(b * MEML + key) * 2048 + h * 256); float d = 0.f;
#pragma unroll 4
            for (int c = 0; c < 32; ++c) { const u32x4 w = kp[c]; const float* qq = qs + 8 * c;
                d += qq[0] * __uint_as_float(w.x << 16) + qq[1] * __uint_as_float(w.x & 0xffff0000u) + qq[2] * __uint_as_float(w.y << 16) + qq[3] * __uint_as_float(w.y & 0xffff0000u)
                   + qq[4] * __uint_as_float(w.z << 16) + qq[5] * __uint_as_float(w.z & 0xffff0000u) + qq[6] * __uint_as_float(w.w << 16) + qq[7] * __uint_as_float(w.w & 0xffff0000u); }
            sc[i] = d; mx = fmaxf(mx, d); }
        mx = wave_max(mx);
        float lsum = 0.f;
#pragma unroll
        for (int i = 0; i < 4; ++i) { sc[i] = expf(sc[i] - mx); lsum += sc[i]; }
        lsum = wave_sum(lsum);
        float o[4] = {0.f, 0.f, 0.f, 0.f};
#pragma unroll
        for (int i = 0; i < 4; ++i)
            for (int j = 0; j < 64; ++j) { const int key = 64 * i + j; const float pj = __shfl(sc[i], j); const bf16_t* vp = KV + (size_t)(b * MEML + key) * 2048 + 1024 + h * 256 + lane;
                o[0] += pj * bf2f(vp[0]); o[1] += pj * bf2f(vp[64]); o[2] += pj * bf2f(vp[128]); o[3] += pj * bf2f(vp[192]); }
        const float inv = 1.0f / lsum;
#pragma unroll
        for (int jj = 0; jj < 4; ++jj) O[(size_t)row * 1024 + h * 256 + lane + 64 * jj] = f2bf(o[jj] * inv);
        __builtin_amdgcn_wave_barrier();
    }
}

__device__ __forceinline__ void xattn_units(unsigned char* lds, const Params& p, int l, int unit0, int unit_step) {
    unsigned char* wsl = p.ws; asm volatile("" : "+s"(wsl));
    const bf16_t* Qb = (const bf16_t*)(wsl + WS_B2); bf16_t* O = (bf16_t*)(wsl + WS_B3);
    const bf16_t* KX = (const bf16_t*)(wsl + WS_KVX) + (size_t)l * MM * 1024; const bf16_t* VT = (const bf16_t*)(wsl + WS_VTX) + (size_t)l * 1024 * MM;
    const int tid = tid_l(), lane = tid & 63, wid = tid >> 6, q = lane & 31, h = lane >> 5;
#ifndef XREP_A
#define XREP_A 1
#endif
#ifndef XREP_B
#define XREP_B 1
#endif
#ifndef XREP_S
#define XREP_S 1
#endif
    for (int unit = unit0; unit < 256; unit += unit_step) {
        const int pm = unit >> 2, hd = unit & 3, b = pm >> 3;
        const int row = pm * 256 + wid * 32 + q;
        const bf16_t* qp = Qb + (size_t)row * 1024 + hd * 256 + 8 * h;
#pragma unroll 4
        for (int i = 0; i < 16; ++i) { const int id = tid + 512 * i, key = id >> 5, ch = id & 31;
            const u32x4 w = gld<u32x4>(KX + (size_t)(b * MEML + key) * 1024 + hd * 256 + ch * 8);
            *(u32x4*)(lds + key * 528 + ch * 16) = w; }
        __syncthreads();
        f32x16 sacc[8];
        {
#pragma unroll
        for (int kt = 0; kt < 8; ++kt)
#pragma unroll
            for (int r = 0; r < 16; ++r) sacc[kt][r] = 0.f;
#pragma unroll 4
        for (int ks = 0; ks < 16; ++ks) {
            const s16x8 qf = gld<s16x8>(qp + 16 * ks);
#pragma unroll
            for (int kt = 0; kt < 8; ++kt) { const s16x8 kf = *(const s16x8*)(lds + (32 * kt + q) * 528 + (16 * ks + 8 * h) * 2);
                sacc[kt] = __builtin_amdgcn_mfma_f32_32x32x16_bf16(kf, qf, sacc[kt], 0, 0, 0); }
        }
        }
        float mx = -3.0e38f;
#pragma unroll
        for (int kt = 0; kt < 8; ++kt)
#pragma unroll
            for (int r = 0; r < 16; ++r) mx = fmaxf(mx, sacc[kt][r]);
        mx = fmaxf(mx, __shfl_xor(mx, 32));
        float ls = 0.f;
        s16x8 pf[8][2];
#pragma unroll
        for (int kt = 0; kt < 8; ++kt) {
#pragma unroll
            for (int r = 0; r < 16; ++r) { const float e = __builtin_amdgcn_exp2f(sacc[kt][r] - mx); sacc[kt][r] = e; ls += e; }
#pragma unroll
            for (int s2 = 0; s2 < 2; ++s2) { u32x4 w;
                w.x = cvt_pk_bf16(sacc[kt][8 * s2 + 0], sacc[kt][8 * s2 + 1]); w.y = cvt_pk_bf16(sacc[kt][8 * s2 + 2], sacc[kt][8 * s2 + 3]);
                w.z = cvt_pk_bf16(sacc[kt][8 * s2 + 4], sacc[kt][8 * s2 + 5]); w.w = cvt_pk_bf16(sacc[kt][8 * s2 + 6], sacc[kt][8 * s2 + 7]);
                pf[kt][s2] = __builtin_bit_cast(s16x8, w); }
        }
        ls += __shfl_xor(ls, 32);
        const float inv = 1.0f / ls;
        __syncthreads();
#pragma unroll 8
        for (int i = 0; i < 16; ++i) { const int id = tid + 512 * i, d = id >> 5, ch = id & 31; const u32x4 w = gld<u32x4>(VT + (size_t)(hd * 256 + d) * MM + b * MEML + ch * 8);
            unsigned char* gp_ = lds + d * 528 + (ch >> 1) * 32 + (ch & 1) * 8;
            *(u32x2*)gp_ = (u32x2){w.x, w.y}; *(u32x2*)(gp_ + 16) = (u32x2){w.z, w.w}; }
        __syncthreads();
#pragma unroll 1
        for (int dt = 0; dt < 8; ++dt) {
            f32x16 oacc;
#pragma unroll
            for (int r = 0; r < 16; ++r) oacc[r] = 0.f;
            const unsigned char* vb = lds + (32 * dt + q) * 528 + 16 * h;
#pragma unroll
            for (int kt = 0; kt < 8; ++kt)
#pragma unroll
                for (int s2 = 0; s2 < 2; ++s2) {
                    const s16x8 vf = *(const s16x8*)(vb + (32 * kt + 16 * s2) * 2);
                    oacc = __builtin_amdgcn_mfma_f32_32x32x16_bf16(vf, pf[kt][s2], oacc, 0, 0, 0);
                }
            __syncthreads();
            unsigned char* ow = lds + (32 * dt) * 528 + wid * 2048 + q * 64 + 8 * h;
#pragma unroll
            for (int g = 0; g < 4; ++g) { u32x2 w; w.x = cvt_pk_bf16(oacc[4 * g + 0] * inv, oacc[4 * g + 1] * inv); w.y = cvt_pk_bf16(oacc[4 * g + 2] * inv, oacc[4 * g + 3] * inv);
                *(u32x2*)(ow + 16 * g) = w; }
        }
        __builtin_amdgcn_wave_barrier();
        {
          const unsigned char* orow = lds + ((lane & 31) >> 2) * (32 * 528) + wid * 2048 + (lane & 3) * 16;
          bf16_t* obase = O + (size_t)(pm * 256 + wid * 32) * 1024 + hd * 256 + 8 * (lane & 31);
#pragma unroll
          for (int i = 0; i < 16; ++i) { const int r = (lane >> 5) + 2 * i; gst<u32x4>(obase + (size_t)r * 1024, *(const u32x4*)(orow + r * 64)); }
        }
        __syncthreads();
    }
}

__device__ __forceinline__ void sgu_naive(unsigned char* lds, const Params& p, int i) {
    unsigned char* wsl = p.ws; asm volatile("" : "+s"(wsl));
    bf16_t* U = (bf16_t*)(wsl + WS_B0); const bf16_t* V = (const bf16_t*)(wsl + WS_B1); const bf16_t* G = (const bf16_t*)(wsl + WS_B2); const float* LNS = (const float*)(wsl + WS_LNS);
    const float* lng = p.in[9] + i * 1024; const float* lnb = p.in[10] + i * 1024; const float* Ws = p.in[11] + (size_t)i * 4 * 128 * 128; const float* bs = p.in[12] + i * 4 * 128;
    float* vn = (float*)lds;
    float* mu = vn + 128 * 256;
    float* rsd = mu + 128;
    const int tid = tid_l();
    for (int item = bid_l(); item < 128 * 4; item += gridDim.x) {
        const int chunk = item >> 2, g = item & 3, row0 = chunk * 128;
        if (tid < 128) { float s = 0.f, q = 0.f;
            for (int k = 0; k < 4; ++k) { s += LNS[(size_t)k * M + row0 + tid]; q += LNS[(size_t)(4 + k) * M + row0 + tid]; }
            const float m = s * (1.0f / 1024.f); const float var = q * (1.0f / 1024.f) - m * m; mu[tid] = m; rsd[tid] = rsqrtf(fmaxf(var, 0.f) + EPS); }
        __syncthreads();
#pragma unroll 2
        for (int e = tid; e < 128 * 256; e += NT) { const int j = e >> 8, c = e & 255, col = g * 256 + c;
            vn[e] = (bf2f(V[(size_t)(row0 + j) * 1024 + col]) - mu[j]) * rsd[j] * lng[col] + lnb[col]; }
        __syncthreads();
#pragma unroll 1
        for (int e = tid; e < 128 * 256; e += NT) { const int ii = e >> 8, c = e & 255, col = g * 256 + c; const float* wr = Ws + (size_t)g * 128 * 128 + (size_t)ii * 128;
            float acc = 0.f;
#pragma unroll 4
            for (int j = 0; j <= ii; ++j) acc += wr[j] * vn[j * 256 + c];
            acc += bs[g * 128 + ii];
            const size_t off = (size_t)(row0 + ii) * 1024 + col;
            U[off] = f2bf(bf2f(U[off]) * acc * bf2f(G[off])); }
        __syncthreads();
    }
}

constexpr size_t WS_WP = WS_B2, WS_VP = WS_B2 + 16 * MiB;
__device__ __forceinline__ void xattn_prep(unsigned char* lds, const Params& p, int l) {
    unsigned char* wsl = p.ws; asm volatile("" : "+s"(wsl));
    const bf16_t* KX = (const bf16_t*)(wsl + WS_KVX) + (size_t)l * MM * 1024; const bf16_t* VX = (const bf16_t*)(wsl + WS_VTX) + (size_t)l * MM * 1024;
    const bf16_t* WQ = (const bf16_t*)(wsl + WS_WXQ) + (size_t)l * 1024 * 1024; const bf16_t* WO = (const bf16_t*)(wsl + WS_WXO) + (size_t)l * 1024 * 1024;
    for (int j = bid_l(); j < 256; j += gridDim.x) {
        const int jj = j & 127, b = jj >> 4, hd = (jj >> 2) & 3, t4 = jj & 3;
        const bf16_t* A; const bf16_t* Bt; bf16_t* dst;
        if (j < 128) { A = KX + (size_t)(b * MEML) * 1024 + hd * 256; Bt = WQ + (size_t)(t4 * 256) * 1024 + hd * 256; dst = (bf16_t*)(wsl + WS_WP) + (size_t)(b * 1024 + hd * 256) * 1024 + t4 * 256; }
        else         { A = WO + (size_t)(t4 * 256) * 1024 + hd * 256; Bt = VX + (size_t)(b * MEML) * 1024 + hd * 256; dst = (bf16_t*)(wsl + WS_VP) + (size_t)(b * 1024 + t4 * 256) * 1024 + hd * 256; }
        EpiTile E{dst};
        run_gemm<1>(lds, A, A, 256, Bt, 256, 256, 256, E, 1 << 20, 0, 1 << 20, 0, 1, 0, 1024, 1024);
    }
}
__device__ __forceinline__ void xattn_s(unsigned char* lds, const Params& p) {
    unsigned char* wsl = p.ws; asm volatile("" : "+s"(wsl));
    for (int i = 0;; ++i) {
        const int pu = pg8::static_unit(M, 1024, (int)gridDim.x, bid_l(), i); if (pu < 0) break;
        const int pm = __builtin_amdgcn_readfirstlane(pu >> 16), hd = __builtin_amdgcn_readfirstlane(pu & 65535), b = pm >> 3;
        const bf16_t* A = (const bf16_t*)(wsl + WS_XB) + (size_t)(pm * 256) * 1024;
        EpiSoftmaxP E{(bf16_t*)(wsl + WS_B0) + (size_t)(pm * 256) * 1024 + hd * 256, (const float*)(wsl + WS_RS) + pm * 256, lds + 131072};
        run_gemm<1>(lds, A, A, 1024, (const bf16_t*)(wsl + WS_WP) + (size_t)(b * 1024 + hd * 256) * 1024, 256, 256, 1024, E, 1 << 20, 0, 1 << 20, 0, 1, 0, 1024, 1024);
    }
}
__device__ __forceinline__ void xattn_o(unsigned char* lds, const Params& p, const int dry) {
    unsigned char* wsl = p.ws; asm volatile("" : "+s"(wsl));
    for (int i = 0;; ++i) {
        const int pu = pg8::static_unit(M, 1024, (int)gridDim.x, bid_l(), i); if (pu < 0) break;
        const int pm = __builtin_amdgcn_readfirstlane(pu >> 16), pn = __builtin_amdgcn_readfirstlane(pu & 65535), b = pm >> 3;
        const bf16_t* A = (const bf16_t*)(wsl + WS_B0) + (size_t)(pm * 256) * 1024;
        EpiResid E{(bf16_t*)(wsl + WS_XB) + (size_t)(pm * 256) * 1024 + pn * 256, (float*)(wsl + WS_RS) + (size_t)pn * M + pm * 256, lds + 131072, dry};
        run_gemm<1>(lds, A, A, 1024, (const bf16_t*)(wsl + WS_VP) + (size_t)(b * 1024 + pn * 256) * 1024, 256, 256, 1024, E, 1 << 20, 0, 1 << 20, 0, 1, 0, 1024, 1024);
    }
}

__device__ __forceinline__ void sgu_mfma(unsigned char* lds, const Params& p, int i, const int dry) {
    unsigned char* wsl = p.ws; asm volatile("" : "+s"(wsl));
    bf16_t* U = (bf16_t*)(wsl + WS_B0); const bf16_t* V = (const bf16_t*)(wsl + WS_B1); const bf16_t* G = (const bf16_t*)(wsl + WS_B2); const float* LNS = (const float*)(wsl + WS_LNS);
    const bf16_t* SW = (const bf16_t*)(wsl + WS_SGUW) + (size_t)i * 4 * 128 * 128;
    const float* lng = p.in[9] + i * 1024; const float* lnb = p.in[10] + i * 1024; const float* bs = p.in[12] + i * 4 * 128;
    const int tid = tid_l(), lane = tid & 63, wid = tid >> 6, q = lane & 31, h = lane >> 5;
    float* mu = (float*)(lds + 73728); float* rsd = mu + 128;
    const unsigned tr_base = (unsigned)(size_t)lds + (unsigned)((8 * h + ((lane & 15) >> 2)) * 576 + (32 * wid + 16 * ((lane >> 4) & 1) + 4 * (lane & 3)) * 2);
    for (int item = bid_l(); item < 128 * 4; item += gridDim.x) {
        const int chunk = item >> 2, g = item & 3, row0 = chunk * 128;
        __syncthreads();
        if (tid < 128) { float sm = 0.f, qq = 0.f;
#pragma unroll
            for (int k = 0; k < 4; ++k) { sm += LNS[(size_t)k * M + row0 + tid]; qq += LNS[(size_t)(4 + k) * M + row0 + tid]; }
            const float mm = sm * (1.0f / 1024.f); const float var = qq * (1.0f / 1024.f) - mm * mm; mu[tid] = mm; rsd[tid] = rsqrtf(fmaxf(var, 0.f) + EPS); }
        __syncthreads();
#pragma unroll 2
        for (int k = 0; k < 8; ++k) { const int id = tid + 512 * k, j = id >> 5, c8 = id & 31, col = g * 256 + 8 * c8;
            const u32x4 w = gld<u32x4>(V + (size_t)(row0 + j) * 1024 + col);
            const f32x4 g0 = gld<f32x4>(lng + col), g1 = gld<f32x4>(lng + col + 4), b0 = gld<f32x4>(lnb + col), b1 = gld<f32x4>(lnb + col + 4);
            const float m_ = mu[j], r_ = rsd[j];
            const f32x4 v0 = (f32x4){(bflo(w.x) - m_) * r_ * g0.x + b0.x, (bfhi(w.x) - m_) * r_ * g0.y + b0.y, (bflo(w.y) - m_) * r_ * g0.z + b0.z, (bfhi(w.y) - m_) * r_ * g0.w + b0.w};
            const f32x4 v1 = (f32x4){(bflo(w.z) - m_) * r_ * g1.x + b1.x, (bfhi(w.z) - m_) * r_ * g1.y + b1.y, (bflo(w.w) - m_) * r_ * g1.z + b1.z, (bfhi(w.w) - m_) * r_ * g1.w + b1.w};
            *(u32x4*)(lds + j * 576 + c8 * 16) = pack8(v0, v1); }
        __syncthreads();
        f32x16 acc[4];
#pragma unroll
        for (int it = 0; it < 4; ++it)
#pragma unroll
            for (int e = 0; e < 16; ++e) acc[it][e] = 0.f;
        const bf16_t* wp = SW + (size_t)g * 128 * 128 + (size_t)q * 128 + 8 * h;
#pragma unroll
        for (int ks = 0; ks < 8; ++ks) {
            s16x4 t0, t1; const unsigned a = tr_base + ks * 9216;
            asm volatile("ds_read_b64_tr_b16 %0, %2 offset:0\n\tds_read_b64_tr_b16 %1, %2 offset:2304\n\ts_waitcnt lgkmcnt(0)" : "=&v"(t0), "=&v"(t1) : "v"(a) : "memory");
            const s16x8 vf = __builtin_shufflevector(t0, t1, 0, 1, 2, 3, 4, 5, 6, 7);
#pragma unroll
            for (int it = ks >> 1; it < 4; ++it) { const s16x8 wf = gld<s16x8>(wp + (size_t)(32 * it) * 128 + 16 * ks);
                acc[it] = __builtin_amdgcn_mfma_f32_32x32x16_bf16(vf, wf, acc[it], 0, 0, 0); }
        }
        __syncthreads();
#pragma unroll
        for (int it = 0; it < 4; ++it)
#pragma unroll
            for (int gg = 0; gg < 4; ++gg)
                *(f32x4*)(lds + (32 * it + q) * 1040 + (32 * wid + 8 * gg + 4 * h) * 4) = (f32x4){acc[it][4 * gg + 0], acc[it][4 * gg + 1], acc[it][4 * gg + 2], acc[it][4 * gg + 3]};
        __syncthreads();
#pragma unroll 2
        for (int k = 0; k < 8; ++k) { const int id = tid + 512 * k, ii = id >> 5, c8 = id & 31;
            const size_t off = (size_t)(row0 + ii) * 1024 + g * 256 + 8 * c8;
            const u32x4 uu = gld<u32x4>(U + off), gv = gld<u32x4>(G + off);
            const f32x4 d0 = *(const f32x4*)(lds + ii * 1040 + c8 * 32), d1 = *(const f32x4*)(lds + ii * 1040 + c8 * 32 + 16);
            const float bias = gld<float>(bs + g * 128 + ii);
            const f32x4 o0 = (f32x4){(d0.x + bias) * bflo(uu.x) * bflo(gv.x), (d0.y + bias) * bfhi(uu.x) * bfhi(gv.x), (d0.z + bias) * bflo(uu.y) * bflo(gv.y), (d0.w + bias) * bfhi(uu.y) * bfhi(gv.y)};
            const f32x4 o1 = (f32x4){(d1.x + bias) * bflo(uu.z) * bflo(gv.z), (d1.y + bias) * bfhi(uu.z) * bfhi(gv.z), (d1.z + bias) * bflo(uu.w) * bflo(gv.w), (d1.w + bias) * bfhi(uu.w) * bfhi(gv.w)};
            if (!dry) wst16(U, off * 2, pack8(o0, o1)); }
    }
}
__device__ __forceinline__ void conv_sguw(const Params& p) {
    unsigned char* wsl = p.ws; asm volatile("" : "+s"(wsl));
    bf16_t* SW = (bf16_t*)(wsl + WS_SGUW);
    for (int e = blockIdx.x * NT + tid_l(); e < 2 * 4 * 128 * 128; e += gridDim.x * NT) { const int ii = (e >> 7) & 127, j = e & 127; SW[e] = f2bf(j <= ii ? p.in[11][e] : 0.f); }
}

__device__ __forceinline__ void s5_naive(const Params& p, int i) {
    unsigned char* wsl = p.ws; asm volatile("" : "+s"(wsl));
    bf16_t* XD = (bf16_t*)(wsl + WS_B3);
    const int tidl = tid_l(), lane = tidl & 63, wid = tidl >> 6;
    if (wid != 0) return;
    for (int item = bid_l(); item < BATCH * 32; item += gridDim.x) {
        const int b = item >> 5, g = item & 31;
        const float dt = expf(p.in[15][i * 32 + g]);
        const float ar = p.in[13][(i * 32 + g) * 64 + lane], ai = p.in[14][(i * 32 + g) * 64 + lane];
        const float mag = expf(dt * ar), abr = mag * cosf(dt * ai), abi = mag * sinf(dt * ai);
        const float nr = abr - 1.0f, ni = abi, inv = 1.0f / (ar * ar + ai * ai);
        const float cr = (nr * ar + ni * ai) * inv, ci = (ni * ar - nr * ai) * inv;
        float bbr[16], bbi[16], cre[16], cim[16];
#pragma unroll
        for (int h = 0; h < 16; ++h) {
            const float br = p.in[16][((size_t)(i * 32 + g) * 64 + lane) * 16 + h], bi = p.in[17][((size_t)(i * 32 + g) * 64 + lane) * 16 + h];
            bbr[h] = cr * br - ci * bi; bbi[h] = cr * bi + ci * br;
            cre[h] = p.in[18][((size_t)(i * 32 + g) * 16 + h) * 64 + lane]; cim[h] = p.in[19][((size_t)(i * 32 + g) * 16 + h) * 64 + lane];
        }
        const float dsk = (lane < 16) ? p.in[20][i * 512 + g * 16 + lane] : 0.f;
        float hr = 0.f, hi = 0.f;
#pragma unroll 1
        for (int t = 0; t < SEQ; ++t) {
            bf16_t* up = XD + (size_t)(b * SEQ + t) * 1024 + g * 16;
            const u32x4 w0 = *(const u32x4*)up, w1 = *(const u32x4*)(up + 8);
            float u[16];
            u[0] = __uint_as_float(w0.x << 16); u[1] = __uint_as_float(w0.x & 0xffff0000u); u[2] = __uint_as_float(w0.y << 16); u[3] = __uint_as_float(w0.y & 0xffff0000u);
            u[4] = __uint_as_float(w0.z << 16); u[5] = __uint_as_float(w0.z & 0xffff0000u); u[6] = __uint_as_float(w0.w << 16); u[7] = __uint_as_float(w0.w & 0xffff0000u);
            u[8] = __uint_as_float(w1.x << 16); u[9] = __uint_as_float(w1.x & 0xffff0000u); u[10] = __uint_as_float(w1.y << 16); u[11] = __uint_as_float(w1.y & 0xffff0000u);
            u[12] = __uint_as_float(w1.z << 16); u[13] = __uint_as_float(w1.z & 0xffff0000u); u[14] = __uint_as_float(w1.w << 16); u[15] = __uint_as_float(w1.w & 0xffff0000u);
            float bur = 0.f, bui = 0.f;
#pragma unroll
            for (int h = 0; h < 16; ++h) { bur += u[h] * bbr[h]; bui += u[h] * bbi[h]; }
            const float nhr = abr * hr - abi * hi + bur, nhi = abr * hi + abi * hr + bui; hr = nhr; hi = nhi;
            float mine = 0.f, umine = 0.f;
#pragma unroll
            for (int h = 0; h < 16; ++h) { const float r = wave_sum(hr * cre[h] - hi * cim[h]); if (lane == h) { mine = r; umine = u[h]; } }
            if (lane < 16) up[lane] = f2bf(gelu_tanh_f(mine + dsk * umine));
        }
    }
}

typedef float f32x4v __attribute__((ext_vector_type(4)));
typedef float f32x2v_ __attribute__((ext_vector_type(2)));
template <int PASS>
__device__ __forceinline__ void s5_pass(float& hr, float& hi, const float (&pwr)[4], const float (&pwi)[4], const pg8::bf16x8 (&bfrag)[8], const pg8::bf16x8 (&cfrag)[4], const f32x4v dsk,
                                        bf16_t* XD, unsigned char* BUw, unsigned char* Hw, int b, int g, int wid, int lane, int tl, int kq, const int dry) {
            bf16_t* ubase = XD + (size_t)(b * SEQ + wid * 256 + tl) * 1024 + g * 16;
            pg8::bf16x8 ufn[2]; u32x2 uen[2];
#pragma unroll
            for (int k2 = 0; k2 < 2; ++k2) { ufn[k2] = (pg8::bf16x8){0, 0, 0, 0, 0, 0, 0, 0}; uen[k2] = (u32x2){0u, 0u};
                if (kq < 2) ufn[k2] = gld<pg8::bf16x8>(ubase + (size_t)(16 * k2) * 1024 + 8 * kq);
                if constexpr (PASS == 1) uen[k2] = gld<u32x2>(ubase + (size_t)(16 * k2) * 1024 + 4 * kq); }
#pragma unroll 1
            for (int tt = 0; tt < 16; ++tt) {
                bf16_t* urow = ubase + (size_t)(16 * tt) * 1024;
                const pg8::bf16x8 ufrag = ufn[0]; const u32x2 ue = uen[0];
                ufn[0] = ufn[1]; uen[0] = uen[1];
                if (tt + 2 < 16) { if (kq < 2) ufn[1] = gld<pg8::bf16x8>(urow + (size_t)32 * 1024 + 8 * kq); if constexpr (PASS == 1) uen[1] = gld<u32x2>(urow + (size_t)32 * 1024 + 4 * kq); }
#pragma unroll
                for (int rt = 0; rt < 8; ++rt) {
                    const f32x4 d = __builtin_amdgcn_mfma_f32_16x16x32_bf16(bfrag[rt], ufrag, (f32x4){0.f, 0.f, 0.f, 0.f}, 0, 0, 0);
                    *(u32x2*)(BUw + tl * 272 + (8 * rt + 2 * kq) * 4) = (u32x2){cvt_pk_bf16(d.x, d.y), cvt_pk_bf16(d.z, d.w)};
                }
                __builtin_amdgcn_wave_barrier();
                float bur[16], bui[16];
#pragma unroll
                for (int t = 0; t < 16; ++t) { const unsigned bw = *(const unsigned*)(BUw + t * 272 + lane * 4); bur[t] = bflo(bw); bui[t] = bfhi(bw); }
#pragma unroll
                for (int j = 0; j < 4; ++j)
#pragma unroll
                    for (int i2 = 1; i2 < 4; ++i2) { const int t = 4 * j + i2;
                        const float lr = fmaf(pwr[0], bur[t - 1], fmaf(-pwi[0], bui[t - 1], bur[t])), li = fmaf(pwr[0], bui[t - 1], fmaf(pwi[0], bur[t - 1], bui[t])); bur[t] = lr; bui[t] = li; }
#pragma unroll
                for (int j = 0; j < 4; ++j) {
                    const float cr = hr, ci = hi;
#pragma unroll
                    for (int i2 = 0; i2 < 4; ++i2) { const int t = 4 * j + i2;
                        const float xr = fmaf(pwr[i2], cr, fmaf(-pwi[i2], ci, bur[t])), xi = fmaf(pwr[i2], ci, fmaf(pwi[i2], cr, bui[t]));
                        if constexpr (PASS == 1) *(unsigned*)(Hw + t * 272 + lane * 4) = cvt_pk_bf16(xr, xi);
                        if (i2 == 3) { hr = xr; hi = xi; } }
                }
                if constexpr (PASS == 1) {
                    __builtin_amdgcn_wave_barrier();
                    f32x4 y = (f32x4){0.f, 0.f, 0.f, 0.f};
#pragma unroll
                    for (int kk = 0; kk < 4; ++kk) { const pg8::bf16x8 hf = *(const pg8::bf16x8*)(Hw + tl * 272 + (32 * kk + 8 * kq) * 2);
                        y = __builtin_amdgcn_mfma_f32_16x16x32_bf16(cfrag[kk], hf, y, 0, 0, 0); }
                    float yy[4] = {y.x + dsk.x * bflo(ue.x), y.y + dsk.y * bfhi(ue.x), y.z + dsk.z * bflo(ue.y), y.w + dsk.w * bfhi(ue.y)};
#pragma unroll
                    for (int r = 0; r < 4; ++r) { const float x = yy[r]; yy[r] = x * fsigmoid(1.5957691216057308f * (x + 0.044715f * x * x * x)); }
                    u32x2 w; w.x = cvt_pk_bf16(yy[0], yy[1]); w.y = cvt_pk_bf16(yy[2], yy[3]);
                    if (!dry) gst<u32x2>(urow + 4 * kq, w);
                }
                __builtin_amdgcn_wave_barrier();
            }
}
__device__ __forceinline__ void s5_mfma(unsigned char* lds, const Params& p, int i, const int dry) {
    unsigned char* wsl = p.ws; asm volatile("" : "+s"(wsl));
    bf16_t* XD = (bf16_t*)(wsl + WS_B3);
    const int tid = tid_l(), lane = tid & 63, wid = tid >> 6, tl = lane & 15, kq = lane >> 4;
    bf16_t* TB = (bf16_t*)lds;
    bf16_t* TC = (bf16_t*)(lds + 4096);
    float* AB = (float*)(lds + 8192);
    float* A256 = (float*)(lds + 8704);
    float* HE = (float*)(lds + 9216);
    unsigned char* BUw = lds + 16384 + wid * 12800;
    unsigned char* Hw = BUw + 8448;
    for (int item = bid_l(); item < BATCH * 32; item += gridDim.x) {
        const int b = item >> 5, g = item & 31;
        __syncthreads();
        if (tid < 64) {
            const int pp = tid;
            const float dt = expf(p.in[15][i * 32 + g]);
            const float ar = p.in[13][(i * 32 + g) * 64 + pp], ai = p.in[14][(i * 32 + g) * 64 + pp];
            const float mag = expf(dt * ar), abr = mag * cosf(dt * ai), abi = mag * sinf(dt * ai);
            const float nr = abr - 1.0f, ni = abi, inv = 1.0f / (ar * ar + ai * ai);
            const float cr = (nr * ar + ni * ai) * inv, ci = (ni * ar - nr * ai) * inv;
#pragma unroll
            for (int h = 0; h < 16; ++h) {
                const float br = p.in[16][((size_t)(i * 32 + g) * 64 + pp) * 16 + h], bi = p.in[17][((size_t)(i * 32 + g) * 64 + pp) * 16 + h];
                TB[(2 * pp) * 16 + h] = f2bf(cr * br - ci * bi); TB[(2 * pp + 1) * 16 + h] = f2bf(cr * bi + ci * br);
                TC[h * 128 + 2 * pp] = f2bf(p.in[18][((size_t)(i * 32 + g) * 16 + h) * 64 + pp]); TC[h * 128 + 2 * pp + 1] = f2bf(-p.in[19][((size_t)(i * 32 + g) * 16 + h) * 64 + pp]);
            }
            AB[pp] = abr; AB[64 + pp] = abi;
            float xr = abr, xi = abi;
#pragma unroll
            for (int k = 0; k < 8; ++k) { const float t2 = xr * xr - xi * xi; xi = 2.0f * xr * xi; xr = t2; }
            A256[pp] = xr; A256[64 + pp] = xi;
        }
        __syncthreads();
        const float abr = AB[lane], abi = AB[64 + lane];
        float pwr[4], pwi[4]; pwr[0] = abr; pwi[0] = abi;
#pragma unroll
        for (int k = 1; k < 4; ++k) { pwr[k] = pwr[k - 1] * abr - pwi[k - 1] * abi; pwi[k] = pwr[k - 1] * abi + pwi[k - 1] * abr; }
        pg8::bf16x8 bfrag[8], cfrag[4];
#pragma unroll
        for (int rt = 0; rt < 8; ++rt) { if (kq < 2) bfrag[rt] = *(const pg8::bf16x8*)(TB + (16 * rt + tl) * 16 + 8 * kq); else bfrag[rt] = (pg8::bf16x8){0, 0, 0, 0, 0, 0, 0, 0}; }
#pragma unroll
        for (int kk = 0; kk < 4; ++kk) cfrag[kk] = *(const pg8::bf16x8*)(TC + tl * 128 + 32 * kk + 8 * kq);
        const f32x4v dsk = *(const f32x4v*)(p.in[20] + i * 512 + g * 16 + 4 * kq);
        float hr = 0.f, hi = 0.f;
#pragma unroll 1
        for (int pass = 0; pass < 2; ++pass) {
            if (pass == 1) {
                HE[(wid * 2 + 0) * 64 + lane] = hr; HE[(wid * 2 + 1) * 64 + lane] = hi;
                __syncthreads();
                const float a2r = A256[lane], a2i = A256[64 + lane];
                hr = 0.f; hi = 0.f;
                for (int w2 = 0; w2 < wid; ++w2) { const float er = HE[(w2 * 2 + 0) * 64 + lane], ei = HE[(w2 * 2 + 1) * 64 + lane];
                    const float nr2 = a2r * hr - a2i * hi + er, ni2 = a2r * hi + a2i * hr + ei; hr = nr2; hi = ni2; }
            }
            if (pass == 0) s5_pass<0>(hr, hi, pwr, pwi, bfrag, cfrag, dsk, XD, BUw, Hw, b, g, wid, lane, tl, kq, dry);
            else s5_pass<1>(hr, hi, pwr, pwi, bfrag, cfrag, dsk, XD, BUw, Hw, b, g, wid, lane, tl, kq, dry);
        }
    }
}

__device__ __forceinline__ void final_norm(const Params& p) {
    unsigned char* wsl = p.ws; asm volatile("" : "+s"(wsl));
    const bf16_t* XB = (const bf16_t*)(wsl + WS_XB);
    const int tidl = tid_l(), lane = tidl & 63, gw = blockIdx.x * (NT / 64) + (tidl >> 6), ngw = gridDim.x * (NT / 64);
    for (int row = gw; row < M; row += ngw) {
        const u32x4 a = gld<u32x4>(XB + (size_t)row * DM + 8 * lane), c = gld<u32x4>(XB + (size_t)row * DM + 512 + 8 * lane);
        float v[16] = {bflo(a.x), bfhi(a.x), bflo(a.y), bfhi(a.y), bflo(a.z), bfhi(a.z), bflo(a.w), bfhi(a.w), bflo(c.x), bfhi(c.x), bflo(c.y), bfhi(c.y), bflo(c.z), bfhi(c.z), bflo(c.w), bfhi(c.w)};
        float s = 0.f;
#pragma unroll
        for (int j = 0; j < 16; ++j) s += v[j] * v[j];
        s = wave_sum(s); const float r = rsqrtf(s * (1.0f / DM) + EPS);
        const float* gp = p.in[29] + 8 * lane; float* op = p.out + (size_t)row * DM + 8 * lane;
#pragma unroll
        for (int hh = 0; hh < 2; ++hh) { const f32x4 g0 = gld<f32x4>(gp + 512 * hh), g1 = gld<f32x4>(gp + 512 * hh + 4);
            gst<f32x4>(op + 512 * hh, (f32x4){v[8 * hh + 0] * r * g0.x, v[8 * hh + 1] * r * g0.y, v[8 * hh + 2] * r * g0.z, v[8 * hh + 3] * r * g0.w});
            gst<f32x4>(op + 512 * hh + 4, (f32x4){v[8 * hh + 4] * r * g1.x, v[8 * hh + 5] * r * g1.y, v[8 * hh + 6] * r * g1.z, v[8 * hh + 7] * r * g1.w}); }
    }
}

#define WSL(name) unsigned char* name = p.ws; asm volatile("" : "+s"(name))
#define PBF(ws_, off) ((bf16_t*)((ws_) + (off)))
#define PF32(ws_, off) ((float*)((ws_) + (off)))
#ifndef F_KV
#define F_KV 1
#endif
#ifndef F_G1
#define F_G1 1
#endif
#ifndef F_G1U
#define F_G1U 1
#endif
#ifndef F_GG
#define F_GG 1
#endif
#ifndef F_G2
#define F_G2 1
#endif
#ifndef F_G1O
#define F_G1O 1
#endif
#ifndef F_GLU
#define F_GLU 1
#endif
#ifndef F_G2O
#define F_G2O 1
#endif
#ifndef F_G3
#define F_G3 1
#endif
#ifndef F_G4
#define F_G4 1
#endif
#define XB_TMO      128
#define XB_XCNT(j)  (256  + 64 * (j))
#define XB_XSUB(j)  (1280 + 64 * (j))
#define XB_XGEN(j)  (2304 + 64 * (j))
#define XB_TOP      3328
#define XB_TOPGEN   3392
#define XCD_BAR_WORDS 3456
#define XB_SPIN_CAP (1u << 22)
__device__ __forceinline__ unsigned xb_ld(unsigned* p)              { return __hip_atomic_load(p, __ATOMIC_RELAXED, __HIP_MEMORY_SCOPE_AGENT); }
__device__ __forceinline__ unsigned xb_add(unsigned* p, unsigned v) { return __hip_atomic_fetch_add(p, v, __ATOMIC_RELAXED, __HIP_MEMORY_SCOPE_AGENT); }
__device__ __forceinline__ unsigned xb_xcc_id() { return (unsigned)__builtin_amdgcn_s_getreg((3 << 11) | 20) & 0xFu; }
#define XB_SPIN(cond, bar) do { unsigned _sp = 0; while (cond) { __builtin_amdgcn_s_sleep(1); \
    if ((++_sp & 255u) == 0u) { if (xb_ld(&(bar)[XB_TMO])) break; if (_sp > XB_SPIN_CAP) { atomicAdd(&(bar)[XB_TMO], 1u); break; } } } } while (0)
struct XcdBarrier { unsigned* bar; unsigned x; volatile PG8_LAS unsigned* st; };
__device__ __forceinline__ XcdBarrier xcd_barrier_post(unsigned* bar, volatile PG8_LAS unsigned* st) {
    XcdBarrier b; b.bar = bar; b.x = xb_xcc_id(); b.st = st;
    if (threadIdx.x == 0) (void)xb_add(&bar[XB_XCNT(b.x)], 1u);
    return b;
}
__device__ __forceinline__ void xcd_barrier_complete(unsigned* bar, unsigned x, unsigned& nloc, unsigned& nx) {
    const unsigned G = gridDim.x * gridDim.y * gridDim.z;
    unsigned sum, cnt, mine, sp = 0u;
    for (;;) {
        sum = 0u; cnt = 0u; mine = 0u;
#pragma unroll
        for (unsigned j = 0; j < 16; ++j) { const unsigned c = xb_ld(&bar[XB_XCNT(j)]); sum += c; cnt += (c > 0u) ? 1u : 0u; mine = (j == x) ? c : mine; }
        if (sum == G) break;
        __builtin_amdgcn_s_sleep(1);
        if ((++sp & 255u) == 0u) { if (xb_ld(&bar[XB_TMO])) break; if (sp > XB_SPIN_CAP) { atomicAdd(&bar[XB_TMO], 1u); break; } }
    }
    nloc = mine > 0u ? mine : 1u; nx = cnt > 0u ? cnt : 1u;
}
__device__ __forceinline__ void xcd_barrier(const XcdBarrier& b, const bool release = true) {
    asm volatile("s_waitcnt vmcnt(0)" ::: "memory");
    __syncthreads();
    if (threadIdx.x == 0) {
        unsigned* bar = b.bar;
        __builtin_amdgcn_s_waitcnt(0);
        unsigned nloc = b.st[0], nx = b.st[1];
        if (nloc == 0u) { xcd_barrier_complete(bar, b.x, nloc, nx); b.st[0] = nloc; b.st[1] = nx; }
        const unsigned old = xb_add(&bar[XB_XSUB(b.x)], 1u);
        const unsigned gen = old / nloc;
        if (old + 1u == (gen + 1u) * nloc) {
            if (release) { __builtin_amdgcn_fence(__ATOMIC_RELEASE, "agent"); asm volatile("s_waitcnt vmcnt(0)" ::: "memory"); }
            const unsigned og = xb_add(&bar[XB_TOP], 1u);
            const unsigned tg = og / nx;
            if (og + 1u != (tg + 1u) * nx) XB_SPIN(xb_ld(&bar[XB_TOP]) < (tg + 1u) * nx, bar);
            __builtin_amdgcn_fence(__ATOMIC_ACQUIRE, "agent");
            xb_add(&bar[XB_XGEN(b.x)], 1u);
            asm volatile("s_waitcnt vmcnt(0)" ::: "memory");
        } else {
            XB_SPIN(xb_ld(&bar[XB_XGEN(b.x)]) == gen, bar);
            __builtin_amdgcn_fence(__ATOMIC_ACQUIRE, "agent");
            asm volatile("s_waitcnt vmcnt(0)" ::: "memory");
        }
    }
    __syncthreads();
}

#ifndef REPEAT_MASK
#define REPEAT_MASK 0
#endif
#ifndef SYNC_REP
#define SYNC_REP 1
#endif
#define REPN(ty) (((REPEAT_MASK >> (ty)) & 1) ? 2 : 1)
#define RUN(ty, ...) do { for (int rep_ = 0; rep_ < REPN(ty); ++rep_) { int dry = rep_; asm volatile("" : "+s"(dry)); __VA_ARGS__ } } while (0)
#define GSYNC() do { for (int sr_ = 0; sr_ < SYNC_REP; ++sr_) xcd_barrier(xbar); } while (0)
#ifndef WT_SYNC
#define WT_SYNC 1
#endif
#define GSYNC_WT() do { for (int sr_ = 0; sr_ < SYNC_REP; ++sr_) xcd_barrier(xbar, !WT_SYNC); } while (0)
__global__ void __launch_bounds__(NT) mega(Params p) {
    extern __shared__ __attribute__((aligned(16))) unsigned char lds[];
    if (threadIdx.x < 2) ((volatile PG8_LAS unsigned*)((PG8_LAS unsigned char*)lds + 143360))[threadIdx.x] = 0u;
    __syncthreads();
    const XcdBarrier xbar = xcd_barrier_post((unsigned*)p.ws, (volatile PG8_LAS unsigned*)((PG8_LAS unsigned char*)lds + 143360));
    constexpr size_t SEG = (size_t)(WS_B1 - WS_B0) / 2;

    RUN(0, {
        WSL(ws);
#ifndef PREP
#define PREP 0
#endif
        init_rows(p); if (PREP & 1) init_rows(p);
        cvt_wvb(p);
        cvt_wxqn(p);
        conv_sguw(p);
        for (int pr_ = 0; pr_ < ((PREP & 4) ? 2 : 1); ++pr_) {
        int tc = 0;
        for (int l = 0; l < 4; ++l) conv_job(lds, p.in[26] + (size_t)l * 1024 * 2048, 2048, 0, 2048, 1024, PBF(ws, WS_WKVT) + (size_t)l * 2048 * 1024, nullptr, 1.0f, tc);
        conv_inproj(lds, p, 0, tc);
        for (int ig = 0; ig < 8; ++ig) conv_job(lds, p.in[4] + (size_t)ig * 256 * 256, 256, 0, 256, 256, PBF(ws, WS_PWT) + (size_t)ig * 256 * 256, nullptr, 1.0f, tc);
        for (int i = 0; i < 2; ++i) conv_job(lds, p.in[6] + (size_t)i * 2048 * 1024, 1024, 0, 1024, 2048, PBF(ws, WS_WOAB) + (size_t)i * 1024 * 2048, nullptr, 1.0f, tc);
        for (int i = 0; i < 2; ++i) conv_job(lds, p.in[23] + (size_t)i * 1536 * 1024, 1024, 0, 1024, 1536, PBF(ws, WS_WOCD) + (size_t)i * 1024 * 1536, nullptr, 1.0f, tc);
        for (int l = 0; l < 4; ++l) conv_job(lds, p.in[27] + (size_t)l * 1024 * 1024, 1024, 0, 1024, 1024, PBF(ws, WS_WXO) + (size_t)l * 1024 * 1024, nullptr, 1.0f, tc);
        for (int i = 0; i < 2; ++i)
            for (int j = 0; j < 4; ++j) {
                conv_job(lds, p.in[21] + (size_t)i * 512 * 512, 512, 128 * j, 128, 512, PBF(ws, WS_GLU) + (size_t)i * 1024 * 512 + (size_t)(256 * j) * 512, nullptr, 1.0f, tc);
                conv_job(lds, p.in[22] + (size_t)i * 512 * 512, 512, 128 * j, 128, 512, PBF(ws, WS_GLU) + (size_t)i * 1024 * 512 + (size_t)(256 * j + 128) * 512, nullptr, 1.0f, tc);
            }
        }
        (void)dry;
    });
    GSYNC();
    RUN(1, {
        WSL(ws);
        for (int ig = 0; ig < 8; ++ig) { const int vcf = (int)blockIdx.x - 4 * ig;
            EpiFold E{PBF(ws, WS_WUT) + (size_t)(ig >> 2) * 1024 * WIN_LD + (size_t)(ig & 3) * 256 * WIN_LD, p.in[5] + (ig >> 2) * 1024 + (ig & 3) * 256};
            run_gemm<1>(lds, PBF(ws, WS_PWT) + (size_t)ig * 256 * 256, PBF(ws, WS_PWT) + (size_t)ig * 256 * 256, 256, PBF(ws, WS_WVB) + (size_t)ig * 1024 * 256, 256, 1024, 256, E, 1 << 20, 0, 1 << 20, 0, 4, (vcf >= 0 && vcf < 4) ? vcf : -1, 256); }
        const int hg = (int)gridDim.x >> 1;
        { EpiProj E{PBF(ws, WS_KVX), (size_t)MM * 1024, nullptr, 0u, nullptr, -1, 0, 1024, nullptr}; run_gemm<F_KV>(lds, PBF(ws, WS_MEMNB), PBF(ws, WS_MEMNB), 1024, PBF(ws, WS_WKVT), MM, 4096, 1024, E, 1 << 20, 0, 4, 4, hg, (int)blockIdx.x < hg ? (int)blockIdx.x : -1); }
        { EpiProj E{PBF(ws, WS_VTX), (size_t)MM * 1024, nullptr, 0u, nullptr, -1, 0, 1024, nullptr}; run_gemm<F_KV>(lds, PBF(ws, WS_MEMNB), PBF(ws, WS_MEMNB), 1024, PBF(ws, WS_WKVT) + (size_t)1024 * 1024, MM, 4096, 1024, E, 1 << 20, 0, 4, 4, hg, (int)blockIdx.x >= hg ? (int)blockIdx.x - hg : -1); }
        (void)dry;
    });
    GSYNC();

#pragma unroll 1
    for (int l = 0; l < 4; ++l) {
        const int i = l >> 1;
        if ((l & 1) == 0) {
            RUN(2, {
            { WSL(ws); EpiProj E{PBF(ws, WS_B0), SEG, PF32(ws, WS_RS), 0u, nullptr, -1, 1, 1024, nullptr, 7u, (bf16_t*)p.out};
              run_gemm<F_G1, EpiProj, false>(lds, PBF(ws, WS_XB), PBF(ws, WS_XB), 1024, PBF(ws, WS_WIN), M, 4096, 1024, E, 1 << 20, 0, 1 << 20, 0, 0, 0, 1024, WIN_LD, PBF(ws, WS_WUT) + (size_t)i * 1024 * WIN_LD, 12); }
            (void)dry; });
            GSYNC();
            RUN(3, { dil_attn_mfma(lds, p, dry); });
            GSYNC();
            RUN(4, { WSL(ws); EpiGates E{EpiGateA{PBF(ws, WS_B0), PF32(ws, WS_RS), dry}, EpiGateB{PBF(ws, WS_B1), PBF(ws, WS_B3), PF32(ws, WS_RS), dry}};
                     run_gemm<F_GG>(lds, PBF(ws, WS_XB), PBF(ws, WS_XB), 1024, PBF(ws, WS_WIN) + (size_t)3072 * WIN_LD, M, 2048, 1024, E, 1 << 20, 0, 1 << 20, 0, 0, 0, 1024, WIN_LD); });
            GSYNC();
            RUN(5, { WSL(ws); EpiResid E{PBF(ws, WS_XB), PF32(ws, WS_RS), lds + 131072, dry}; run_gemm<F_G2>(lds, PBF(ws, WS_B0), PBF(ws, WS_B1), 1024, PBF(ws, WS_WOAB) + (size_t)i * 1024 * 2048, M, 1024, 2048, E); });
        } else {
            RUN(6, { WSL(ws); EpiProj E{PBF(ws, WS_B0), SEG, PF32(ws, WS_RS), (3u << 4) | (2u << 6), PF32(ws, WS_LNS), 1, 1, 1024, lds + 131072}; run_gemm<F_G1O, EpiProj, false>(lds, PBF(ws, WS_XB), PBF(ws, WS_XB), 1024, PBF(ws, WS_WIN), M, 4096, 1024, E, 1 << 20, 0, 1 << 20, 0, 0, 0, 1024, WIN_LD); (void)dry; });
            GSYNC();
            RUN(7, { s5_mfma(lds, p, i, dry); __syncthreads(); });
            RUN(13, { sgu_mfma(lds, p, i, dry); __syncthreads(); });
            GSYNC();
            RUN(8, { WSL(ws); EpiGlu E{PBF(ws, WS_B3) + 512, dry}; run_gemm<F_GLU>(lds, PBF(ws, WS_B3), PBF(ws, WS_B3), 512, PBF(ws, WS_GLU) + (size_t)i * 1024 * 512, M, 1024, 512, E); });
            GSYNC();
            RUN(9, { WSL(ws); EpiResid E{PBF(ws, WS_XB), PF32(ws, WS_RS), lds + 131072, dry}; run_gemm<F_G2O>(lds, PBF(ws, WS_B0), PBF(ws, WS_B3) + 512, 1024, PBF(ws, WS_WOCD) + (size_t)i * 1024 * 1536, M, 1024, 1536, E); });
        }
        RUN(10, { xattn_prep(lds, p, l); (void)dry; });
        GSYNC_WT();
        RUN(11, {
            { int tc = 0; if (l < 3) conv_inproj(lds, p, l + 1, tc); }
            __syncthreads();
            xattn_s(lds, p);
            (void)dry; });
        GSYNC_WT();
        RUN(12, { xattn_o(lds, p, dry); });
        GSYNC_WT();
    }
    final_norm(p);
}

extern "C" void kernel_launch(void* const* d_in, const int* in_sizes, int n_in, void* d_out, int out_size, void* d_ws, size_t ws_size, hipStream_t stream) {
    static int grid = 0;
    if (grid == 0) {
        if (n_in != 30 || out_size != M * DM || ws_size < WS_END) { fprintf(stderr, "kernel_launch: unexpected shapes n_in %d out %d ws %zu\n", n_in, out_size, ws_size); grid = -1; return; }
        int dev = 0, cus = 0, per_cu = 0;
        (void)hipGetDevice(&dev);
        (void)hipDeviceGetAttribute(&cus, hipDeviceAttributeMultiprocessorCount, dev);
        (void)hipFuncSetAttribute((const void*)mega, hipFuncAttributeMaxDynamicSharedMemorySize, LDS_BYTES);
        (void)hipOccupancyMaxActiveBlocksPerMultiprocessor(&per_cu, (const void*)mega, NT, LDS_BYTES);
        if (per_cu < 1) per_cu = 1;
        grid = cus * per_cu;
    }
    if (grid < 0) return;
    Params p{};
    for (int i = 0; i < 30; ++i) p.in[i] = (const float*)d_in[i];
    p.out = (float*)d_out; p.ws = (unsigned char*)d_ws;
    (void)hipMemsetAsync(d_ws, 0, 16384, stream);
    void* args[] = {&p};
    hipError_t e = hipLaunchCooperativeKernel((void*)mega, dim3(grid), dim3(NT), args, LDS_BYTES, stream);
    if (e != hipSuccess) fprintf(stderr, "cooperative launch failed: %s (grid %d)\n", hipGetErrorString(e), grid);
}
```

Before: 1.764 ms.

## Add sliding-window pooling, S5 MFMA pass0, fused final norm, odd-layer projection epilogue

Bundles several independent optimizations. Multi-scale pooling for large windows now uses a running sliding sum in LDS instead of re-summing each window. The S5 first pass becomes an MFMA product with precomputed per-group tables, and S5 work items are remapped across XCDs. The odd-layer input projection gets a dedicated epilogue that fuses the gate and a column-interleaved weight layout. The last cross-attention output GEMM fuses the residual add and final RMSNorm. Attention output stores are widened through a lane swap. These changes add code complexity, and the fused final path depends on the grid being exactly 256.

```diff
diff --git a/kernel.hip b/kernel.hip
--- a/kernel.hip
+++ b/kernel.hip
@@ -18,6 +18,7 @@
 constexpr size_t WS_RS = 1 * MiB;
 constexpr size_t WS_LNS = 2 * MiB;
 constexpr size_t WS_SGUW = 3 * MiB;
+constexpr size_t WS_S5W = 4 * MiB;
 constexpr size_t WS_XB = 8 * MiB;
 constexpr size_t WS_B0 = 40 * MiB, WS_B1 = 72 * MiB, WS_B2 = 104 * MiB, WS_B3 = 136 * MiB;
 constexpr size_t WS_KVX = 168 * MiB;
@@ -41,6 +42,24 @@
 #define GAS __attribute__((address_space(1)))
 template <class T> __device__ __forceinline__ T gld(const void* p) { return *(const GAS T*)p; }
 template <class T> __device__ __forceinline__ void gst(void* p, T v) { *(GAS T*)p = v; }
+#ifndef POOL_SLIDE
+#define POOL_SLIDE 1
+#endif
+#ifndef POOL_NP
+#define POOL_NP 4
+#endif
+#ifndef S5_XCD_MAP
+#define S5_XCD_MAP 1
+#endif
+#ifndef S5_MFMA_PASS0
+#define S5_MFMA_PASS0 1
+#endif
+#ifndef ABL
+#define ABL 0
+#endif
+#ifndef FUSE_FINAL
+#define FUSE_FINAL 1
+#endif
 #ifndef WT_STORES
 #define WT_STORES 1
 #endif
@@ -141,7 +160,11 @@
         conv_job(lds, src, 6144, 5120, 1024, 1024, W + (size_t)4096 * WIN_LD, g, 1.0f, tc, WIN_LD, wt);
     } else {
         const float* src = p.in[8] + (size_t)i * 1024 * 4096; const float* g = p.in[7] + i * 1024;
-        conv_job(lds, src, 4096, 0, 4096, 1024, W, g, 1.0f, tc, WIN_LD, wt);
+        for (int j = 0; j < 8; ++j) {
+            conv_job(lds, src, 4096, 128 * j, 128, 1024, W + (size_t)(256 * j) * WIN_LD, g, 1.0f, tc, WIN_LD, wt);
+            conv_job(lds, src, 4096, 2048 + 128 * j, 128, 1024, W + (size_t)(256 * j + 128) * WIN_LD, g, 1.0f, tc, WIN_LD, wt); }
+        conv_job(lds, src, 4096, 1024, 1024, 1024, W + (size_t)2048 * WIN_LD, g, 1.0f, tc, WIN_LD, wt);
+        conv_job(lds, src, 4096, 3072, 1024, 1024, W + (size_t)3072 * WIN_LD, g, 1.0f, tc, WIN_LD, wt);
     }
 }
 
@@ -497,8 +520,49 @@
 #pragma unroll
             for (int m = 0; m < 4; ++m) rsv[ai][m] = rstd_of(RS, R0 + ai * 128 + wr * 64 + m * 16 + fr);
         for (int id = tid; id < 271 * 32; id += NT) { const int rl = id >> 5, ch = id & 31;
-            if (rl >= 15 || tb != 0) *(PG8_LAS u32x4*)(lds + rl * 528 + ch * 16) = gld<u32x4>(U + (size_t)(R0 - 15 + rl) * 1024 + C0 + ch * 8); }
+            if (rl >= 15 || tb != 0) *(PG8_LAS u32x4*)(lds + rl * 528 + ch * 16) = gld<u32x4>(U + (size_t)(R0 - 15 + rl) * 1024 + C0 + ch * 8);
+            else *(PG8_LAS u32x4*)(lds + rl * 528 + ch * 16) = (u32x4){0u, 0u, 0u, 0u}; }
         asm volatile("s_waitcnt vmcnt(0) lgkmcnt(0)" ::: "memory"); __builtin_amdgcn_s_barrier(); asm volatile("" ::: "memory");
+        if (POOL_SLIDE && w >= 8) {
+#pragma unroll 1
+            for (int ps = 0; ps < POOL_NP; ++ps) {
+              constexpr int CP = 32 / POOL_NP, RS_ = CP / 2;
+              const int ch = ps * CP + (tid % CP), r0 = RS_ * (tid / CP);
+              PG8_LAS unsigned char* col = lds + ch * 16 + (r0 + 15) * 528;
+              f32x4 s0 = (f32x4){0.f, 0.f, 0.f, 0.f}, s1 = s0;
+              for (int i = 1; i < w; ++i) { const u32x4 a = *(const PG8_LAS u32x4*)(col - i * 528);
+                  s0 += (f32x4){bflo(a.x), bfhi(a.x), bflo(a.y), bfhi(a.y)}; s1 += (f32x4){bflo(a.z), bfhi(a.z), bflo(a.w), bfhi(a.w)}; }
+              u32x4 Pp[RS_];
+#pragma unroll
+              for (int i = 0; i < RS_; ++i) {
+                  const u32x4 cn = *(const PG8_LAS u32x4*)(col + i * 528);
+                  const f32x4 c0 = (f32x4){bflo(cn.x), bfhi(cn.x), bflo(cn.y), bfhi(cn.y)}, c1 = (f32x4){bflo(cn.z), bfhi(cn.z), bflo(cn.w), bfhi(cn.w)};
+                  s0 += c0; s1 += c1;
+                  const int t = (R0 + r0 + i) & (SEQ - 1); const float inv = 1.0f / (float)((t + 1 < w) ? (t + 1) : w);
+                  Pp[i] = pack8(s0 * inv - c0, s1 * inv - c1);
+                  if (i + 1 < RS_) { const u32x4 od = *(const PG8_LAS u32x4*)(col + (i + 1 - w) * 528);
+                      s0 -= (f32x4){bflo(od.x), bfhi(od.x), bflo(od.y), bfhi(od.y)}; s1 -= (f32x4){bflo(od.z), bfhi(od.z), bflo(od.w), bfhi(od.w)}; }
+              }
+              asm volatile("s_waitcnt lgkmcnt(0)" ::: "memory"); __builtin_amdgcn_s_barrier(); asm volatile("" ::: "memory");
+#pragma unroll
+              for (int i = 0; i < RS_; ++i) *(PG8_LAS u32x4*)(col + i * 528) = Pp[i];
+            }
+            asm volatile("s_waitcnt lgkmcnt(0)" ::: "memory"); __builtin_amdgcn_s_barrier(); asm volatile("" ::: "memory");
+#pragma unroll
+            for (int ai = 0; ai < 2; ++ai)
+#pragma unroll
+                for (int m = 0; m < 4; ++m) { const int rloc = ai * 128 + wr * 64 + m * 16 + fr, row = R0 + rloc; float rs = rsv[ai][m]; asm volatile("" : "+v"(rs));
+#pragma unroll
+                    for (int bj = 0; bj < 2; ++bj) {
+                        f32x4 g0 = acc[ai][bj][m][0] * rs, g1 = acc[ai][bj][m][1] * rs;
+                        g0.x = fsilu(g0.x); g0.y = fsilu(g0.y); g0.z = fsilu(g0.z); g0.w = fsilu(g0.w); g1.x = fsilu(g1.x); g1.y = fsilu(g1.y); g1.z = fsilu(g1.z); g1.w = fsilu(g1.w);
+                        const u32x4 pv = *(const PG8_LAS u32x4*)(lds + (15 + rloc) * 528 + (128 * bj + wc * 32 + 8 * fq) * 2);
+                        const f32x4 o0 = (f32x4){bflo(pv.x) * g0.x, bfhi(pv.x) * g0.y, bflo(pv.y) * g0.z, bfhi(pv.y) * g0.w};
+                        const f32x4 o1 = (f32x4){bflo(pv.z) * g1.x, bfhi(pv.z) * g1.y, bflo(pv.w) * g1.z, bfhi(pv.w) * g1.w};
+                        if (!dry) wst16(A1, ((size_t)row * 1024 + C0 + 128 * bj + wc * 32 + 8 * fq) * 2, pack8(o0, o1));
+                    } }
+            return;
+        }
 #pragma unroll
         for (int ai = 0; ai < 2; ++ai)
 #pragma unroll
@@ -537,6 +601,8 @@
         else { pg8::Unit v; v.pm = u.pm; v.pn = u.pn - 4; gb.fused(acc, v, wr, wc, fr, fq, lds); }
     }
 };
+struct XcdBarrier;
+__device__ __forceinline__ void xcd_barrier(const XcdBarrier& b, const bool release = true);
 struct EpiResid {
     static constexpr bool MUTATES = false;
     static constexpr bool HAS_ROWSCALE = false;
@@ -578,6 +644,52 @@
         asm volatile("s_waitcnt lgkmcnt(0)" ::: "memory"); __builtin_amdgcn_s_barrier(); asm volatile("" ::: "memory");
         const int t = (wr * 4 + wc) * 64 + fr + 16 * fq;
         if (t < 256 && !dry) wst4(RSn, ((size_t)u.pn * M + u.pm * 256 + t) * 4, (P[t * 4 + 0] + P[t * 4 + 1]) + (P[t * 4 + 2] + P[t * 4 + 3]));
+    }
+};
+struct EpiResidFinal {
+    static constexpr bool MUTATES = true;
+    static constexpr bool HAS_ROWSCALE = false;
+    static constexpr bool IDEMPOTENT = false;
+    static constexpr bool HAS_FUSED = false;
+    const bf16_t* XB; float* RSn; const float* RSall; const float* gain; float* out; unsigned char* scr; const XcdBarrier* xb;
+    __device__ __forceinline__ void row(int row, int colbase, float (&v)[8]) const { (void)row; (void)colbase; (void)v; }
+    __device__ __forceinline__ void operator()(const AccT& acc, const pg8::Unit& u, int wr, int wc, int fr, int fq) const { (void)acc; (void)u; (void)wr; (void)wc; (void)fr; (void)fq; }
+    __device__ __forceinline__ void mut(AccT& acc, const pg8::Unit& u, int wr, int wc, int fr, int fq) const {
+        (void)u;
+        const int cb = wc * 32 + 8 * fq, row0 = wr * 64 + fr, t = (wr * 4 + wc) * 64 + fr + 16 * fq;
+        PG8_LAS float* P = (PG8_LAS float*)scr; PG8_LAS float* R = P + 1024;
+#pragma unroll
+        for (int ai = 0; ai < 2; ++ai) {
+            u32x4 ov[4][2];
+#pragma unroll
+            for (int m = 0; m < 4; ++m)
+#pragma unroll
+                for (int bj = 0; bj < 2; ++bj) ov[m][bj] = gld<u32x4>(XB + (size_t)(row0 + ai * 128 + m * 16) * 1024 + cb + 128 * bj);
+#pragma unroll
+            for (int m = 0; m < 4; ++m) { float q = 0.f;
+#pragma unroll
+                for (int bj = 0; bj < 2; ++bj) { const u32x4 o = ov[m][bj];
+                    const f32x4 x0 = (f32x4){bflo(o.x), bfhi(o.x), bflo(o.y), bfhi(o.y)} + acc[ai][bj][m][0], x1 = (f32x4){bflo(o.z), bfhi(o.z), bflo(o.w), bfhi(o.w)} + acc[ai][bj][m][1];
+                    acc[ai][bj][m][0] = x0; acc[ai][bj][m][1] = x1;
+                    q += (x0.x * x0.x + x0.y * x0.y) + (x0.z * x0.z + x0.w * x0.w) + (x1.x * x1.x + x1.y * x1.y) + (x1.z * x1.z + x1.w * x1.w); }
+                q = quad_rows_sum(q);
+                if (fq == 0) P[(ai * 128 + wr * 64 + m * 16 + fr) * 4 + wc] = q; }
+        }
+        asm volatile("s_waitcnt lgkmcnt(0)" ::: "memory"); __builtin_amdgcn_s_barrier(); asm volatile("" ::: "memory");
+        if (t < 256) wst4(RSn, (size_t)t * 4, (P[t * 4 + 0] + P[t * 4 + 1]) + (P[t * 4 + 2] + P[t * 4 + 3]));
+        xcd_barrier(*xb, false);
+        if (t < 256) R[t] = rsqrtf(((gld<float>(RSall + t) + gld<float>(RSall + (size_t)M + t)) + (gld<float>(RSall + (size_t)2 * M + t) + gld<float>(RSall + (size_t)3 * M + t))) * (1.0f / DM) + EPS);
+        f32x4 gv[2][2];
+#pragma unroll
+        for (int bj = 0; bj < 2; ++bj) { gv[bj][0] = gld<f32x4>(gain + cb + 128 * bj); gv[bj][1] = gld<f32x4>(gain + cb + 128 * bj + 4); }
+        asm volatile("s_waitcnt vmcnt(0) lgkmcnt(0)" ::: "memory"); __builtin_amdgcn_s_barrier(); asm volatile("" ::: "memory");
+#pragma unroll
+        for (int ai = 0; ai < 2; ++ai)
+#pragma unroll
+            for (int m = 0; m < 4; ++m) { const int rl = ai * 128 + wr * 64 + m * 16 + fr; const float rs = R[rl];
+#pragma unroll
+                for (int bj = 0; bj < 2; ++bj) { float* op = out + (size_t)rl * 1024 + cb + 128 * bj;
+                    gst<f32x4>(op, acc[ai][bj][m][0] * rs * gv[bj][0]); gst<f32x4>(op + 4, acc[ai][bj][m][1] * rs * gv[bj][1]); } }
     }
 };
 struct EpiGlu {
@@ -695,6 +807,71 @@
             for (int m = 0; m < 4; ++m) { const int row = row0 + ai * 128 + m * 16;
 #pragma unroll
                 for (int bj = 0; bj < 2; ++bj) wst16(dst, ((size_t)row * 1024 + cb + 128 * bj) * 2, pack8(acc[ai][bj][m][0], acc[ai][bj][m][1])); }
+    }
+};
+struct EpiProjOdd {
+    static constexpr bool MUTATES = false;
+    static constexpr bool HAS_ROWSCALE = true;
+    static constexpr bool IDEMPOTENT = true;
+    static constexpr bool HAS_FUSED = false;
+    bf16_t* UG; bf16_t* VC; bf16_t* XG; const float* RS; float* LNS; unsigned char* scr;
+    __device__ __forceinline__ float row_scale(int row) const { return rstd_of(RS, row); }
+    __device__ __forceinline__ void row(int row, int colbase, float (&v)[8]) const {
+        const float rs = rstd_of(RS, row); const int pn = colbase >> 8, tx = colbase & 255;
+        if (pn < 8) {
+#pragma unroll
+            for (int j = 0; j < 4; ++j) UG[(size_t)row * 1024 + 128 * pn + tx + 32 * j] = f2bf(v[j] * rs * silu_f(v[j + 4] * rs));
+        } else {
+            const int t = pn - 8, seg = t >> 2; float s0 = 0.f, q0 = 0.f;
+#pragma unroll
+            for (int j = 0; j < 8; ++j) { const int c = (t & 3) * 256 + tx + 32 * j; float x = v[j] * rs; s0 += x; q0 += x * x;
+                if (seg == 1 && c >= 512) x = silu_f(x);
+                (seg ? XG : VC)[(size_t)row * 1024 + c] = f2bf(x); }
+            if (seg == 0) { s0 = half_sum32(s0); q0 = half_sum32(q0); if ((threadIdx.x & 31) == 0) { LNS[(size_t)(t & 3) * M + row] = s0; LNS[(size_t)(4 + (t & 3)) * M + row] = q0; } }
+        }
+    }
+    __device__ __forceinline__ void operator()(const AccT& acc, const pg8::Unit& u, int wr, int wc, int fr, int fq) const { scaled(acc, u, wr, wc, fr, fq, (PG8_LAS float*)nullptr, true); }
+    __device__ __forceinline__ void scaled(const AccT& acc, const pg8::Unit& u, int wr, int wc, int fr, int fq, PG8_LAS float* rtab, const bool wt) const {
+        const int row0 = u.pm * 256 + wr * 64 + fr;
+        if (u.pn < 8) {
+            const int cb = u.pn * 128 + wc * 32 + 8 * fq;
+#pragma unroll
+            for (int ai = 0; ai < 2; ++ai)
+#pragma unroll
+                for (int m = 0; m < 4; ++m) { const int row = row0 + ai * 128 + m * 16; const float rs = rtab ? rtab[ai * 128 + wr * 64 + m * 16 + fr] : rstd_of(RS, row);
+                    const f32x4 a0 = acc[ai][0][m][0] * rs, a1 = acc[ai][0][m][1] * rs, g0 = acc[ai][1][m][0] * rs, g1 = acc[ai][1][m][1] * rs;
+                    const f32x4 o0 = (f32x4){a0.x * fsilu(g0.x), a0.y * fsilu(g0.y), a0.z * fsilu(g0.z), a0.w * fsilu(g0.w)}, o1 = (f32x4){a1.x * fsilu(g1.x), a1.y * fsilu(g1.y), a1.z * fsilu(g1.z), a1.w * fsilu(g1.w)};
+                    st16(UG, ((size_t)row * 1024 + cb) * 2, pack8(o0, o1), wt); }
+            return;
+        }
+        const int t = u.pn - 8, seg = t >> 2, cb = (t & 3) * 256 + wc * 32 + 8 * fq;
+        bf16_t* base = seg ? XG : VC;
+        const bool st = (seg == 0), act = (seg == 1) && ((t & 3) >= 2);
+        PG8_LAS float* P = (PG8_LAS float*)scr;
+#pragma unroll
+        for (int ai = 0; ai < 2; ++ai)
+#pragma unroll
+            for (int m = 0; m < 4; ++m) {
+                const int row = row0 + ai * 128 + m * 16; const float rs = rtab ? rtab[ai * 128 + wr * 64 + m * 16 + fr] : rstd_of(RS, row);
+                float sm = 0.f, q = 0.f;
+#pragma unroll
+                for (int bj = 0; bj < 2; ++bj) {
+                    f32x4 v0 = acc[ai][bj][m][0] * rs, v1 = acc[ai][bj][m][1] * rs;
+                    if (st) { sm += (v0.x + v0.y) + (v0.z + v0.w) + (v1.x + v1.y) + (v1.z + v1.w);
+                              q += (v0.x * v0.x + v0.y * v0.y) + (v0.z * v0.z + v0.w * v0.w) + (v1.x * v1.x + v1.y * v1.y) + (v1.z * v1.z + v1.w * v1.w); }
+                    if (act) { v0.x = fsilu(v0.x); v0.y = fsilu(v0.y); v0.z = fsilu(v0.z); v0.w = fsilu(v0.w); v1.x = fsilu(v1.x); v1.y = fsilu(v1.y); v1.z = fsilu(v1.z); v1.w = fsilu(v1.w); }
+                    st16(base, ((size_t)row * 1024 + cb + 128 * bj) * 2, pack8(v0, v1), wt);
+                }
+                if (st) { sm = quad_rows_sum(sm); q = quad_rows_sum(q);
+                          if (fq == 0) { const int rl = ai * 128 + wr * 64 + m * 16 + fr; P[(rl * 4 + wc) * 2] = sm; P[(rl * 4 + wc) * 2 + 1] = q; } }
+            }
+        if (st) {
+            asm volatile("s_waitcnt lgkmcnt(0)" ::: "memory"); __builtin_amdgcn_s_barrier(); asm volatile("" ::: "memory");
+            const int tt = (wr * 4 + wc) * 64 + fr + 16 * fq;
+            if (tt < 256) { const float sm = (P[(tt * 4 + 0) * 2] + P[(tt * 4 + 1) * 2]) + (P[(tt * 4 + 2) * 2] + P[(tt * 4 + 3) * 2]);
+                            const float q = (P[(tt * 4 + 0) * 2 + 1] + P[(tt * 4 + 1) * 2 + 1]) + (P[(tt * 4 + 2) * 2 + 1] + P[(tt * 4 + 3) * 2 + 1]);
+                            gst<float>(LNS + (size_t)(t & 3) * M + u.pm * 256 + tt, sm); gst<float>(LNS + (size_t)(4 + (t & 3)) * M + u.pm * 256 + tt, q); }
+        }
     }
 };
 template <int FAST, class Epi, bool TAIL = true>
@@ -929,12 +1106,17 @@
                             *(u32x2*)(OST + tau * 128 + (((8 * dt + 2 * gg + h) ^ fsw) * 8)) = w; }
                 } else if (!dry) {
                     const float inv = 1.0f / l;
-                    bf16_t* op = Ob + (size_t)(rowb + qtok) * 1024 + hd * 64 + 4 * h;
+                    const size_t ob = ((size_t)(rowb + qtok) * 1024 + hd * 64 + 8 * h) * 2;
 #pragma unroll
                     for (int dt = 0; dt < 2; ++dt)
 #pragma unroll
-                        for (int gg = 0; gg < 4; ++gg) { u32x2 w; w.x = cvt_pk_bf16(oacc[dt][4 * gg + 0] * inv, oacc[dt][4 * gg + 1] * inv); w.y = cvt_pk_bf16(oacc[dt][4 * gg + 2] * inv, oacc[dt][4 * gg + 3] * inv);
-                            gst<u32x2>(op + 32 * dt + 8 * gg, w); }
+                        for (int k = 0; k < 4; k += 2) {
+                            u32x2 wa, wb;
+                            wa.x = cvt_pk_bf16(oacc[dt][4 * k + 0] * inv, oacc[dt][4 * k + 1] * inv); wa.y = cvt_pk_bf16(oacc[dt][4 * k + 2] * inv, oacc[dt][4 * k + 3] * inv);
+                            wb.x = cvt_pk_bf16(oacc[dt][4 * k + 4] * inv, oacc[dt][4 * k + 5] * inv); wb.y = cvt_pk_bf16(oacc[dt][4 * k + 6] * inv, oacc[dt][4 * k + 7] * inv);
+                            const auto rx = __builtin_amdgcn_permlane32_swap(wa.x, wb.x, false, false); const auto ry = __builtin_amdgcn_permlane32_swap(wa.y, wb.y, false, false);
+                            st16(Ob, ob + (size_t)(32 * dt + 8 * k) * 2, (u32x4){rx[0], ry[0], rx[1], ry[1]}, false);
+                        }
                 }
             }
             __syncthreads();
@@ -1135,6 +1317,16 @@
     }
 }
 
+__device__ __forceinline__ void xattn_o_final(unsigned char* lds, const Params& p, const XcdBarrier& xbar) {
+    unsigned char* wsl = p.ws; asm volatile("" : "+s"(wsl));
+    const int pu = pg8::static_unit(M, 1024, 256, bid_l(), 0);
+    const int pm = __builtin_amdgcn_readfirstlane(pu >> 16), pn = __builtin_amdgcn_readfirstlane(pu & 65535), b = pm >> 3;
+    const bf16_t* A = (const bf16_t*)(wsl + WS_B0) + (size_t)(pm * 256) * 1024;
+    EpiResidFinal E{(const bf16_t*)(wsl + WS_XB) + (size_t)(pm * 256) * 1024 + pn * 256, (float*)(wsl + WS_RS) + (size_t)pn * M + pm * 256, (const float*)(wsl + WS_RS) + pm * 256,
+                    p.in[29] + pn * 256, p.out + (size_t)(pm * 256) * 1024 + pn * 256, lds + 131072, &xbar};
+    run_gemm<1>(lds, A, A, 1024, (const bf16_t*)(wsl + WS_VP) + (size_t)(b * 1024 + pn * 256) * 1024, 256, 256, 1024, E, 1 << 20, 0, 1 << 20, 0, 1, 0, 1024, 1024);
+}
+
 __device__ __forceinline__ void sgu_mfma(unsigned char* lds, const Params& p, int i, const int dry) {
     unsigned char* wsl = p.ws; asm volatile("" : "+s"(wsl));
     bf16_t* U = (bf16_t*)(wsl + WS_B0); const bf16_t* V = (const bf16_t*)(wsl + WS_B1); const bf16_t* G = (const bf16_t*)(wsl + WS_B2); const float* LNS = (const float*)(wsl + WS_LNS);
@@ -1159,20 +1351,23 @@
             const f32x4 v0 = (f32x4){(bflo(w.x) - m_) * r_ * g0.x + b0.x, (bfhi(w.x) - m_) * r_ * g0.y + b0.y, (bflo(w.y) - m_) * r_ * g0.z + b0.z, (bfhi(w.y) - m_) * r_ * g0.w + b0.w};
             const f32x4 v1 = (f32x4){(bflo(w.z) - m_) * r_ * g1.x + b1.x, (bfhi(w.z) - m_) * r_ * g1.y + b1.y, (bflo(w.w) - m_) * r_ * g1.z + b1.z, (bfhi(w.w) - m_) * r_ * g1.w + b1.w};
             *(u32x4*)(lds + j * 576 + c8 * 16) = pack8(v0, v1); }
+#pragma unroll
+        for (int k = 0; k < 4; ++k) { const int id = tid + 512 * k, wrow = id >> 4, c16 = id & 15;
+            *(u32x4*)(lds + 74752 + wrow * 272 + c16 * 16) = gld<u32x4>(SW + (size_t)g * 128 * 128 + (size_t)wrow * 128 + 8 * c16); }
         __syncthreads();
         f32x16 acc[4];
 #pragma unroll
         for (int it = 0; it < 4; ++it)
 #pragma unroll
             for (int e = 0; e < 16; ++e) acc[it][e] = 0.f;
-        const bf16_t* wp = SW + (size_t)g * 128 * 128 + (size_t)q * 128 + 8 * h;
+        const unsigned char* wl = lds + 74752 + q * 272 + 16 * h;
 #pragma unroll
         for (int ks = 0; ks < 8; ++ks) {
             s16x4 t0, t1; const unsigned a = tr_base + ks * 9216;
             asm volatile("ds_read_b64_tr_b16 %0, %2 offset:0\n\tds_read_b64_tr_b16 %1, %2 offset:2304\n\ts_waitcnt lgkmcnt(0)" : "=&v"(t0), "=&v"(t1) : "v"(a) : "memory");
             const s16x8 vf = __builtin_shufflevector(t0, t1, 0, 1, 2, 3, 4, 5, 6, 7);
 #pragma unroll
-            for (int it = ks >> 1; it < 4; ++it) { const s16x8 wf = gld<s16x8>(wp + (size_t)(32 * it) * 128 + 16 * ks);
+            for (int it = ks >> 1; it < 4; ++it) { const s16x8 wf = *(const s16x8*)(wl + (32 * it) * 272 + 32 * ks);
                 acc[it] = __builtin_amdgcn_mfma_f32_32x32x16_bf16(vf, wf, acc[it], 0, 0, 0); }
         }
         __syncthreads();
@@ -1185,11 +1380,11 @@
 #pragma unroll 2
         for (int k = 0; k < 8; ++k) { const int id = tid + 512 * k, ii = id >> 5, c8 = id & 31;
             const size_t off = (size_t)(row0 + ii) * 1024 + g * 256 + 8 * c8;
-            const u32x4 uu = gld<u32x4>(U + off), gv = gld<u32x4>(G + off);
+            const u32x4 uu = gld<u32x4>(U + off);
             const f32x4 d0 = *(const f32x4*)(lds + ii * 1040 + c8 * 32), d1 = *(const f32x4*)(lds + ii * 1040 + c8 * 32 + 16);
             const float bias = gld<float>(bs + g * 128 + ii);
-            const f32x4 o0 = (f32x4){(d0.x + bias) * bflo(uu.x) * bflo(gv.x), (d0.y + bias) * bfhi(uu.x) * bfhi(gv.x), (d0.z + bias) * bflo(uu.y) * bflo(gv.y), (d0.w + bias) * bfhi(uu.y) * bfhi(gv.y)};
-            const f32x4 o1 = (f32x4){(d1.x + bias) * bflo(uu.z) * bflo(gv.z), (d1.y + bias) * bfhi(uu.z) * bfhi(gv.z), (d1.z + bias) * bflo(uu.w) * bflo(gv.w), (d1.w + bias) * bfhi(uu.w) * bfhi(gv.w)};
+            const f32x4 o0 = (f32x4){(d0.x + bias) * bflo(uu.x), (d0.y + bias) * bfhi(uu.x), (d0.z + bias) * bflo(uu.y), (d0.w + bias) * bfhi(uu.y)};
+            const f32x4 o1 = (f32x4){(d1.x + bias) * bflo(uu.z), (d1.y + bias) * bfhi(uu.z), (d1.z + bias) * bflo(uu.w), (d1.w + bias) * bfhi(uu.w)};
             if (!dry) wst16(U, off * 2, pack8(o0, o1)); }
     }
 }
@@ -1243,8 +1438,15 @@
 
 typedef float f32x4v __attribute__((ext_vector_type(4)));
 typedef float f32x2v_ __attribute__((ext_vector_type(2)));
+__device__ __forceinline__ float row16_sum_last(float v) {
+    v += __int_as_float(__builtin_amdgcn_update_dpp(0, __float_as_int(v), 0x111, 0xf, 0xf, true));
+    v += __int_as_float(__builtin_amdgcn_update_dpp(0, __float_as_int(v), 0x112, 0xf, 0xf, true));
+    v += __int_as_float(__builtin_amdgcn_update_dpp(0, __float_as_int(v), 0x114, 0xf, 0xf, true));
+    v += __int_as_float(__builtin_amdgcn_update_dpp(0, __float_as_int(v), 0x118, 0xf, 0xf, true));
+    return v;
+}
 template <int PASS>
-__device__ __forceinline__ void s5_pass(float& hr, float& hi, const float (&pwr)[4], const float (&pwi)[4], const pg8::bf16x8 (&bfrag)[8], const pg8::bf16x8 (&cfrag)[4], const f32x4v dsk,
+__device__ __forceinline__ void s5_pass(float& hr, float& hi, const float (&pwr)[4], const float (&pwi)[4], const float p16r, const float p16i, const pg8::bf16x8 (&bfrag)[8], const pg8::bf16x8 (&cfrag)[4], const f32x4v dsk,
                                         bf16_t* XD, unsigned char* BUw, unsigned char* Hw, int b, int g, int wid, int lane, int tl, int kq, const int dry) {
             bf16_t* ubase = XD + (size_t)(b * SEQ + wid * 256 + tl) * 1024 + g * 16;
             pg8::bf16x8 ufn[2]; u32x2 uen[2];
@@ -1267,6 +1469,18 @@
                 float bur[16], bui[16];
 #pragma unroll
                 for (int t = 0; t < 16; ++t) { const unsigned bw = *(const unsigned*)(BUw + t * 272 + lane * 4); bur[t] = bflo(bw); bui[t] = bfhi(bw); }
+                if constexpr (PASS == 0) {
+                    float cr[4], ci[4];
+#pragma unroll
+                    for (int j = 0; j < 4; ++j) { float r = bur[4 * j], im = bui[4 * j];
+#pragma unroll
+                        for (int i2 = 1; i2 < 4; ++i2) { const float nr = fmaf(pwr[0], r, fmaf(-pwi[0], im, bur[4 * j + i2])), ni = fmaf(pwr[0], im, fmaf(pwi[0], r, bui[4 * j + i2])); r = nr; im = ni; }
+                        cr[j] = r; ci[j] = im; }
+                    float sr = cr[0], si = ci[0];
+#pragma unroll
+                    for (int j = 1; j < 4; ++j) { const float nr = fmaf(pwr[3], sr, fmaf(-pwi[3], si, cr[j])), ni = fmaf(pwr[3], si, fmaf(pwi[3], sr, ci[j])); sr = nr; si = ni; }
+                    { const float nr = fmaf(p16r, hr, fmaf(-p16i, hi, sr)), ni = fmaf(p16r, hi, fmaf(p16i, hr, si)); hr = nr; hi = ni; }
+                } else {
 #pragma unroll
                 for (int j = 0; j < 4; ++j)
 #pragma unroll
@@ -1280,6 +1494,7 @@
                         const float xr = fmaf(pwr[i2], cr, fmaf(-pwi[i2], ci, bur[t])), xi = fmaf(pwr[i2], ci, fmaf(pwi[i2], cr, bui[t]));
                         if constexpr (PASS == 1) *(unsigned*)(Hw + t * 272 + lane * 4) = cvt_pk_bf16(xr, xi);
                         if (i2 == 3) { hr = xr; hi = xi; } }
+                }
                 }
                 if constexpr (PASS == 1) {
                     __builtin_amdgcn_wave_barrier();
@@ -1295,6 +1510,44 @@
                 }
                 __builtin_amdgcn_wave_barrier();
             }
+}
+__device__ __forceinline__ void s5_tables(unsigned char* lds, const Params& p, int combo) {
+    unsigned char* wsl = p.ws; asm volatile("" : "+s"(wsl));
+    const int tid = tid_l(), i = combo >> 5, g = combo & 31;
+    bf16_t* TB = (bf16_t*)lds; float* LP = (float*)(lds + 8192);
+    __syncthreads();
+    if (tid < 64) {
+        const int pp = tid;
+        const float dt = expf(p.in[15][i * 32 + g]);
+        const float ar = p.in[13][(i * 32 + g) * 64 + pp], ai = p.in[14][(i * 32 + g) * 64 + pp];
+        const float mag = expf(dt * ar), abr = mag * cosf(dt * ai), abi = mag * sinf(dt * ai);
+        const float nr = abr - 1.0f, ni = abi, inv = 1.0f / (ar * ar + ai * ai);
+        const float cr = (nr * ar + ni * ai) * inv, ci = (ni * ar - nr * ai) * inv;
+#pragma unroll
+        for (int h = 0; h < 16; ++h) {
+            const float br = p.in[16][((size_t)(i * 32 + g) * 64 + pp) * 16 + h], bi = p.in[17][((size_t)(i * 32 + g) * 64 + pp) * 16 + h];
+            TB[(2 * pp) * 16 + h] = f2bf(cr * br - ci * bi); TB[(2 * pp + 1) * 16 + h] = f2bf(cr * bi + ci * br); }
+        float xr = 1.f, xi = 0.f;
+        for (int m = 0; m < 16; ++m) { LP[(tid * 16 + m) * 2] = xr; LP[(tid * 16 + m) * 2 + 1] = xi; const float t2 = xr * abr - xi * abi; xi = xr * abi + xi * abr; xr = t2; }
+    }
+    __syncthreads();
+    { const int r = tid >> 2, pp = r >> 1, c = r & 1, s0 = 4 * (tid & 3);
+      bf16_t* dst = (bf16_t*)(wsl + WS_S5W) + (size_t)combo * 128 * 256 + (size_t)r * 256;
+      float bre[16], bim[16];
+#pragma unroll
+      for (int h8 = 0; h8 < 2; ++h8) { const u32x4 tr = *(const u32x4*)(TB + (2 * pp) * 16 + 8 * h8), ti = *(const u32x4*)(TB + (2 * pp + 1) * 16 + 8 * h8);
+          bre[8 * h8 + 0] = bflo(tr.x); bre[8 * h8 + 1] = bfhi(tr.x); bre[8 * h8 + 2] = bflo(tr.y); bre[8 * h8 + 3] = bfhi(tr.y); bre[8 * h8 + 4] = bflo(tr.z); bre[8 * h8 + 5] = bfhi(tr.z); bre[8 * h8 + 6] = bflo(tr.w); bre[8 * h8 + 7] = bfhi(tr.w);
+          bim[8 * h8 + 0] = bflo(ti.x); bim[8 * h8 + 1] = bfhi(ti.x); bim[8 * h8 + 2] = bflo(ti.y); bim[8 * h8 + 3] = bfhi(ti.y); bim[8 * h8 + 4] = bflo(ti.z); bim[8 * h8 + 5] = bfhi(ti.z); bim[8 * h8 + 6] = bflo(ti.w); bim[8 * h8 + 7] = bfhi(ti.w); }
+#pragma unroll
+      for (int ss = 0; ss < 4; ++ss) { const int sx = s0 + ss; const float lr = LP[(pp * 16 + 15 - sx) * 2], li = LP[(pp * 16 + 15 - sx) * 2 + 1];
+          const float ka = lr, kb = c ? li : -li;
+#pragma unroll
+          for (int h8 = 0; h8 < 2; ++h8) { float v[8];
+#pragma unroll
+              for (int j = 0; j < 8; ++j) v[j] = c ? (ka * bim[8 * h8 + j] + kb * bre[8 * h8 + j]) : (ka * bre[8 * h8 + j] + kb * bim[8 * h8 + j]);
+              u32x4 o; o.x = cvt_pk_bf16(v[0], v[1]); o.y = cvt_pk_bf16(v[2], v[3]); o.z = cvt_pk_bf16(v[4], v[5]); o.w = cvt_pk_bf16(v[6], v[7]);
+              wst16(dst, (size_t)(16 * sx + 8 * h8) * 2, o); } } }
+    __syncthreads();
 }
 __device__ __forceinline__ void s5_mfma(unsigned char* lds, const Params& p, int i, const int dry) {
     unsigned char* wsl = p.ws; asm volatile("" : "+s"(wsl));
@@ -1308,7 +1561,8 @@
     unsigned char* BUw = lds + 16384 + wid * 12800;
     unsigned char* Hw = BUw + 8448;
     for (int item = bid_l(); item < BATCH * 32; item += gridDim.x) {
-        const int b = item >> 5, g = item & 31;
+        const int it2 = (S5_XCD_MAP && gridDim.x == 256) ? ((item & 7) * 32 + (item >> 3)) : item;
+        const int b = it2 >> 5, g = it2 & 31;
         __syncthreads();
         if (tid < 64) {
             const int pp = tid;
@@ -1334,6 +1588,8 @@
         float pwr[4], pwi[4]; pwr[0] = abr; pwi[0] = abi;
 #pragma unroll
         for (int k = 1; k < 4; ++k) { pwr[k] = pwr[k - 1] * abr - pwi[k - 1] * abi; pwi[k] = pwr[k - 1] * abi + pwi[k - 1] * abr; }
+        float p16r, p16i;
+        { const float t8r = pwr[3] * pwr[3] - pwi[3] * pwi[3], t8i = 2.0f * pwr[3] * pwi[3]; p16r = t8r * t8r - t8i * t8i; p16i = 2.0f * t8r * t8i; }
         pg8::bf16x8 bfrag[8], cfrag[4];
 #pragma unroll
         for (int rt = 0; rt < 8; ++rt) { if (kq < 2) bfrag[rt] = *(const pg8::bf16x8*)(TB + (16 * rt + tl) * 16 + 8 * kq); else bfrag[rt] = (pg8::bf16x8){0, 0, 0, 0, 0, 0, 0, 0}; }
@@ -1341,6 +1597,46 @@
         for (int kk = 0; kk < 4; ++kk) cfrag[kk] = *(const pg8::bf16x8*)(TC + tl * 128 + 32 * kk + 8 * kq);
         const f32x4v dsk = *(const f32x4v*)(p.in[20] + i * 512 + g * 16 + 4 * kq);
         float hr = 0.f, hi = 0.f;
+#if S5_MFMA_PASS0
+        {
+            unsigned char* WS = lds + 16384;
+            float* WT = (float*)(lds + 16384 + 69632);
+            const bool sk2 = false;
+            { const bf16_t* wsg = (const bf16_t*)(wsl + WS_S5W) + (size_t)(i * 32 + g) * 128 * 256;
+#pragma unroll
+              for (int k = 0; k < 8; ++k) { const int id = tid + 512 * k, row = id >> 5, ch = id & 31; *(u32x4*)(WS + row * 528 + ch * 16) = gld<u32x4>(wsg + (size_t)row * 256 + ch * 8); } }
+            if (tid < 64) {
+                float xr = AB[tid], xi = AB[64 + tid];
+#pragma unroll
+                for (int k = 0; k < 4; ++k) { const float t2 = xr * xr - xi * xi; xi = 2.0f * xr * xi; xr = t2; }
+                const float a16r = xr, a16i = xi; float yr = 1.f, yi = 0.f;
+                for (int j = 15; j >= 0; --j) { WT[(tid * 16 + j) * 2] = yr; WT[(tid * 16 + j) * 2 + 1] = yi; const float t2 = yr * a16r - yi * a16i; yi = yr * a16i + yi * a16r; yr = t2; }
+            }
+            __syncthreads();
+            if (!sk2) {
+            const bf16_t* ub = XD + (size_t)(b * SEQ + wid * 256 + 16 * tl + (kq >> 1)) * 1024 + g * 16 + 8 * (kq & 1);
+            pg8::bf16x8 uf[8];
+#pragma unroll
+            for (int kk = 0; kk < 8; ++kk) uf[kk] = gld<pg8::bf16x8>(ub + (size_t)(2 * kk) * 1024);
+#pragma unroll
+            for (int rb = 0; rb < 8; ++rb) {
+                f32x4 acc = (f32x4){0.f, 0.f, 0.f, 0.f};
+#pragma unroll
+                for (int kk = 0; kk < 8; ++kk) acc = __builtin_amdgcn_mfma_f32_16x16x32_bf16(*(const pg8::bf16x8*)(WS + (rb * 16 + tl) * 528 + (kk * 32 + 8 * kq) * 2), uf[kk], acc, 0, 0, 0);
+                const int p0 = 8 * rb + 2 * kq;
+                const float w0r = WT[(p0 * 16 + tl) * 2], w0i = WT[(p0 * 16 + tl) * 2 + 1], w1r = WT[((p0 + 1) * 16 + tl) * 2], w1i = WT[((p0 + 1) * 16 + tl) * 2 + 1];
+                const float e0r = row16_sum_last(w0r * acc.x - w0i * acc.y), e0i = row16_sum_last(w0r * acc.y + w0i * acc.x);
+                const float e1r = row16_sum_last(w1r * acc.z - w1i * acc.w), e1i = row16_sum_last(w1r * acc.w + w1i * acc.z);
+                if (tl == 15) { HE[(wid * 2 + 0) * 64 + p0] = e0r; HE[(wid * 2 + 1) * 64 + p0] = e0i; HE[(wid * 2 + 0) * 64 + p0 + 1] = e1r; HE[(wid * 2 + 1) * 64 + p0 + 1] = e1i; }
+            }
+            }
+            __syncthreads();
+            const float a2r = A256[lane], a2i = A256[64 + lane];
+            for (int w2 = 0; w2 < wid; ++w2) { const float er = HE[(w2 * 2 + 0) * 64 + lane], ei = HE[(w2 * 2 + 1) * 64 + lane];
+                const float nr2 = a2r * hr - a2i * hi + er, ni2 = a2r * hi + a2i * hr + ei; hr = nr2; hi = ni2; }
+            s5_pass<1>(hr, hi, pwr, pwi, p16r, p16i, bfrag, cfrag, dsk, XD, BUw, Hw, b, g, wid, lane, tl, kq, dry);
+        }
+#else
 #pragma unroll 1
         for (int pass = 0; pass < 2; ++pass) {
             if (pass == 1) {
@@ -1351,9 +1647,10 @@
                 for (int w2 = 0; w2 < wid; ++w2) { const float er = HE[(w2 * 2 + 0) * 64 + lane], ei = HE[(w2 * 2 + 1) * 64 + lane];
                     const float nr2 = a2r * hr - a2i * hi + er, ni2 = a2r * hi + a2i * hr + ei; hr = nr2; hi = ni2; }
             }
-            if (pass == 0) s5_pass<0>(hr, hi, pwr, pwi, bfrag, cfrag, dsk, XD, BUw, Hw, b, g, wid, lane, tl, kq, dry);
-            else s5_pass<1>(hr, hi, pwr, pwi, bfrag, cfrag, dsk, XD, BUw, Hw, b, g, wid, lane, tl, kq, dry);
-        }
+            if (pass == 0) s5_pass<0>(hr, hi, pwr, pwi, p16r, p16i, bfrag, cfrag, dsk, XD, BUw, Hw, b, g, wid, lane, tl, kq, dry);
+            else s5_pass<1>(hr, hi, pwr, pwi, p16r, p16i, bfrag, cfrag, dsk, XD, BUw, Hw, b, g, wid, lane, tl, kq, dry);
+        }
+#endif
     }
 }
 
@@ -1441,7 +1738,7 @@
     }
     nloc = mine > 0u ? mine : 1u; nx = cnt > 0u ? cnt : 1u;
 }
-__device__ __forceinline__ void xcd_barrier(const XcdBarrier& b, const bool release = true) {
+__device__ __forceinline__ void xcd_barrier(const XcdBarrier& b, const bool release) {
     asm volatile("s_waitcnt vmcnt(0)" ::: "memory");
     __syncthreads();
     if (threadIdx.x == 0) {
@@ -1474,7 +1771,10 @@
 #ifndef SYNC_REP
 #define SYNC_REP 1
 #endif
-#define REPN(ty) (((REPEAT_MASK >> (ty)) & 1) ? 2 : 1)
+#ifndef REPEAT_N
+#define REPEAT_N 2
+#endif
+#define REPN(ty) (((REPEAT_MASK >> (ty)) & 1) ? REPEAT_N : 1)
 #define RUN(ty, ...) do { for (int rep_ = 0; rep_ < REPN(ty); ++rep_) { int dry = rep_; asm volatile("" : "+s"(dry)); __VA_ARGS__ } } while (0)
 #define GSYNC() do { for (int sr_ = 0; sr_ < SYNC_REP; ++sr_) xcd_barrier(xbar); } while (0)
 #ifndef WT_SYNC
@@ -1519,6 +1819,7 @@
         for (int ig = 0; ig < 8; ++ig) { const int vcf = (int)blockIdx.x - 4 * ig;
             EpiFold E{PBF(ws, WS_WUT) + (size_t)(ig >> 2) * 1024 * WIN_LD + (size_t)(ig & 3) * 256 * WIN_LD, p.in[5] + (ig >> 2) * 1024 + (ig & 3) * 256};
             run_gemm<1>(lds, PBF(ws, WS_PWT) + (size_t)ig * 256 * 256, PBF(ws, WS_PWT) + (size_t)ig * 256 * 256, 256, PBF(ws, WS_WVB) + (size_t)ig * 1024 * 256, 256, 1024, 256, E, 1 << 20, 0, 1 << 20, 0, 4, (vcf >= 0 && vcf < 4) ? vcf : -1, 256); }
+        { const int sh_ = ((int)gridDim.x >= 96) ? 32 : 0; for (int cb_ = (int)blockIdx.x - sh_; cb_ < 64; cb_ += (int)gridDim.x) if (cb_ >= 0) s5_tables(lds, p, cb_); }
         const int hg = (int)gridDim.x >> 1;
         { EpiProj E{PBF(ws, WS_KVX), (size_t)MM * 1024, nullptr, 0u, nullptr, -1, 0, 1024, nullptr}; run_gemm<F_KV>(lds, PBF(ws, WS_MEMNB), PBF(ws, WS_MEMNB), 1024, PBF(ws, WS_WKVT), MM, 4096, 1024, E, 1 << 20, 0, 4, 4, hg, (int)blockIdx.x < hg ? (int)blockIdx.x : -1); }
         { EpiProj E{PBF(ws, WS_VTX), (size_t)MM * 1024, nullptr, 0u, nullptr, -1, 0, 1024, nullptr}; run_gemm<F_KV>(lds, PBF(ws, WS_MEMNB), PBF(ws, WS_MEMNB), 1024, PBF(ws, WS_WKVT) + (size_t)1024 * 1024, MM, 4096, 1024, E, 1 << 20, 0, 4, 4, hg, (int)blockIdx.x >= hg ? (int)blockIdx.x - hg : -1); }
@@ -1542,7 +1843,7 @@
             GSYNC();
             RUN(5, { WSL(ws); EpiResid E{PBF(ws, WS_XB), PF32(ws, WS_RS), lds + 131072, dry}; run_gemm<F_G2>(lds, PBF(ws, WS_B0), PBF(ws, WS_B1), 1024, PBF(ws, WS_WOAB) + (size_t)i * 1024 * 2048, M, 1024, 2048, E); });
         } else {
-            RUN(6, { WSL(ws); EpiProj E{PBF(ws, WS_B0), SEG, PF32(ws, WS_RS), (3u << 4) | (2u << 6), PF32(ws, WS_LNS), 1, 1, 1024, lds + 131072}; run_gemm<F_G1O, EpiProj, false>(lds, PBF(ws, WS_XB), PBF(ws, WS_XB), 1024, PBF(ws, WS_WIN), M, 4096, 1024, E, 1 << 20, 0, 1 << 20, 0, 0, 0, 1024, WIN_LD); (void)dry; });
+            RUN(6, { WSL(ws); EpiProjOdd E{PBF(ws, WS_B0), PBF(ws, WS_B1), PBF(ws, WS_B3), PF32(ws, WS_RS), PF32(ws, WS_LNS), lds + 131072}; run_gemm<F_G1O, EpiProjOdd, false>(lds, PBF(ws, WS_XB), PBF(ws, WS_XB), 1024, PBF(ws, WS_WIN), M, 4096, 1024, E, 1 << 20, 0, 1 << 20, 0, 0, 0, 1024, WIN_LD); (void)dry; });
             GSYNC();
             RUN(7, { s5_mfma(lds, p, i, dry); __syncthreads(); });
             RUN(13, { sgu_mfma(lds, p, i, dry); __syncthreads(); });
@@ -1559,10 +1860,13 @@
             xattn_s(lds, p);
             (void)dry; });
         GSYNC_WT();
-        RUN(12, { xattn_o(lds, p, dry); });
-        GSYNC_WT();
-    }
-    final_norm(p);
+        if (FUSE_FINAL && l == 3 && gridDim.x == 256) { xattn_o_final(lds, p, xbar); }
+        else {
+            RUN(12, { xattn_o(lds, p, dry); });
+            GSYNC_WT();
+        }
+    }
+    if (!(FUSE_FINAL && gridDim.x == 256)) final_norm(p);
 }
 
 extern "C" void kernel_launch(void* const* d_in, const int* in_sizes, int n_in, void* d_out, int out_size, void* d_ws, size_t ws_size, hipStream_t stream) {
```

Result: faster. 1.690 ms (-4.2%).
